# Kernel tuning notes

Measured on AMD Instinct MI355X. Metric: run time of the kernel, lower is better.

The kernel has to match this reference:

```python
"""Hybrid decoder layer with parallel head groups (Hymba-style) mixing two causal token mixers.

Each layer: pre-RMSNorm -> ONE combined input projection whose columns are partitioned into
  * head group A: MoBA block-sparse softmax attention (8 heads x 64, QK-norm, T5 relative bias,
    learned top-3 past-block choice + own causal block, gathered keys/values) with a SiLU gate path
  * head group B: gated DeltaNet (4 heads x 128, short causal depthwise conv on q/k/v, L2-normed q/k,
    per-head decay, chunked delta rule) with gated per-head RMSNorm output
Branch outputs are concatenated over head groups -> ONE output projection -> residual add.

Inputs:  x (BATCH, SEQ, D_MODEL) float32 plus learned parameters.
Output:  (BATCH, SEQ, D_MODEL).
"""
import math
import jax, jax.numpy as jnp
from jax import lax

D_MODEL = 1024
BATCH = 4
SEQ = 8192
DEPTH = 1

ATTN_HEADS = 8
ATTN_HEAD_DIM = 64
ATTN_WIDTH = ATTN_HEADS * ATTN_HEAD_DIM
MOBA_BLOCK = 256
MOBA_TOPK = 3
MOBA_Q_BLOCK = 64
REL_BUCKETS = 32
REL_MAX_DISTANCE = 128
DN_HEADS = 4
DN_HEAD_K = 128
DN_HEAD_V = 128
DN_QK_WIDTH = DN_HEADS * DN_HEAD_K
DN_V_WIDTH = DN_HEADS * DN_HEAD_V
DN_CONV_WIDTH = 4
DN_CONV_CH = 2 * DN_QK_WIDTH + DN_V_WIDTH
DN_CHUNK = 64
D_MIX = ATTN_WIDTH + DN_V_WIDTH
IN_COLS = 4 * ATTN_WIDTH + DN_CONV_CH + DN_V_WIDTH + 2 * DN_HEADS
EPS = 1e-6


def rms_norm(x, w):
    xf = x.astype(jnp.float32)
    y = xf * lax.rsqrt(jnp.mean(xf * xf, axis=-1, keepdims=True) + EPS)
    return (y * w.astype(jnp.float32)).astype(x.dtype)


def l2_norm(x):
    xf = x.astype(jnp.float32)
    return xf * lax.rsqrt(jnp.sum(xf * xf, axis=-1, keepdims=True) + EPS)


def t5_bucket(dist):
    """Unidirectional T5 bucket of distance (query_pos - key_pos >= 0)."""
    n = jnp.maximum(dist, 0)
    max_exact = REL_BUCKETS // 2
    nf = jnp.maximum(n, 1).astype(jnp.float32)
    large = max_exact + (jnp.log(nf / max_exact) / math.log(REL_MAX_DISTANCE / max_exact)
                         * (REL_BUCKETS - max_exact)).astype(jnp.int32)
    large = jnp.minimum(large, REL_BUCKETS - 1)
    return jnp.where(n < max_exact, n, large)


def causal_depthwise_conv(u, w):
    k_w, ch = w.shape
    return lax.conv_general_dilated(u, w[:, None, :], window_strides=(1,), padding=[(k_w - 1, 0)],
                                    dimension_numbers=('NWC', 'WIO', 'NWC'), feature_group_count=ch)


def moba_attention(q, k, v, rel_bias):
    """q, k, v: [B, H, S, D] (QK-normed). Each query attends to its own block (causal) plus the
    top-3 fully-past blocks scored by q . mean(k over block); selected blocks are gathered."""
    B, H, S, D = q.shape
    nb = -(-S // MOBA_BLOCK)
    s_pad = nb * MOBA_BLOCK
    padw = ((0, 0), (0, 0), (0, s_pad - S), (0, 0))
    q, k, v = jnp.pad(q, padw), jnp.pad(k, padw), jnp.pad(v, padw)
    k_blocks = k.reshape(B, H, nb, MOBA_BLOCK, D)
    v_blocks = v.reshape(B, H, nb, MOBA_BLOCK, D)
    n_gate = max(nb, MOBA_TOPK)
    k_mean = jnp.mean(k_blocks.astype(jnp.float32), axis=3)
    k_mean = jnp.pad(k_mean, ((0, 0), (0, 0), (0, n_gate - nb), (0, 0)))
    scale = D ** -0.5
    b_ix = jnp.arange(B)[:, None, None, None]
    h_ix = jnp.arange(H)[None, :, None, None]
    blk_ar = jnp.arange(MOBA_BLOCK)
    nqb = s_pad // MOBA_Q_BLOCK
    q_sweep = jnp.moveaxis(q.reshape(B, H, nqb, MOBA_Q_BLOCK, D), 2, 0)

    def one_query_block(args):
        qb, q_blk = args
        q_pos = qb * MOBA_Q_BLOCK + jnp.arange(MOBA_Q_BLOCK)
        own = (qb * MOBA_Q_BLOCK) // MOBA_BLOCK
        gate = jnp.einsum('bhqd,bhnd->bhqn', q_blk.astype(jnp.float32), k_mean)
        gate = jnp.where(jnp.arange(n_gate) < own, gate, -jnp.inf)
        _, idx = lax.top_k(gate, MOBA_TOPK)
        valid = idx < own
        idx = jnp.minimum(idx, nb - 1)
        k_sel = k_blocks[b_ix, h_ix, idx]
        v_sel = v_blocks[b_ix, h_ix, idx]
        s_sel = jnp.einsum('bhqd,bhqsjd->bhqsj', q_blk, k_sel).astype(jnp.float32) * scale
        dist_sel = q_pos[None, None, :, None, None] - (idx[..., None] * MOBA_BLOCK + blk_ar)
        s_sel = s_sel + rel_bias[t5_bucket(dist_sel), h_ix[..., None]]
        s_sel = jnp.where(valid[..., None], s_sel, -jnp.inf)
        k_own = lax.dynamic_index_in_dim(k_blocks, own, axis=2, keepdims=False)
        v_own = lax.dynamic_index_in_dim(v_blocks, own, axis=2, keepdims=False)
        dist_own = q_pos[:, None] - (own * MOBA_BLOCK + blk_ar)[None, :]
        s_own = (jnp.einsum('bhqd,bhjd->bhqj', q_blk, k_own).astype(jnp.float32) * scale
                 + jnp.moveaxis(rel_bias[t5_bucket(dist_own)], -1, 0))
        s_own = jnp.where(dist_own >= 0, s_own, -jnp.inf)
        logits = jnp.concatenate([s_own, s_sel.reshape(B, H, MOBA_Q_BLOCK, MOBA_TOPK * MOBA_BLOCK)], axis=-1)
        p = jax.nn.softmax(logits, axis=-1).astype(v.dtype)
        p_own = p[..., :MOBA_BLOCK]
        p_sel = p[..., MOBA_BLOCK:].reshape(B, H, MOBA_Q_BLOCK, MOBA_TOPK, MOBA_BLOCK)
        return (jnp.einsum('bhqj,bhjd->bhqd', p_own, v_own)
                + jnp.einsum('bhqsj,bhqsjd->bhqd', p_sel, v_sel))

    out = lax.map(one_query_block, (jnp.arange(nqb), q_sweep))
    out = jnp.moveaxis(out, 0, 2).reshape(B, H, s_pad, D)
    return out[:, :, :S]


def gated_delta_rule_chunked(q, k, v, g, beta):
    """S_t = a_t S_{t-1} (I - b_t k_t k_t^T) + b_t k_t v_t^T (state as k->v map), o_t = S_t^T q_t.
    q, k: [B,H,S,DK] L2-normed; v: [B,H,S,DV]; g: [B,H,S] log decay; beta: [B,H,S]. float32."""
    B, H, S, DK = q.shape
    DV = v.shape[-1]
    C = DN_CHUNK
    n = S // C
    q = (q * DK ** -0.5).reshape(B, H, n, C, DK)
    k = k.reshape(B, H, n, C, DK)
    v = v.reshape(B, H, n, C, DV)
    beta = beta.reshape(B, H, n, C)
    g = jnp.cumsum(g.reshape(B, H, n, C), axis=-1)
    incl = jnp.tril(jnp.ones((C, C), dtype=bool))
    strict = jnp.tril(jnp.ones((C, C), dtype=bool), k=-1)
    diff = g[..., :, None] - g[..., None, :]
    decay = jnp.where(incl, jnp.exp(jnp.where(incl, diff, 0.0)), 0.0)
    kb = k * beta[..., None]
    lmat = jnp.where(strict, jnp.einsum('bhnid,bhnjd->bhnij', kb, k) * decay, 0.0)
    amat = lmat + jnp.eye(C, dtype=jnp.float32)
    u = lax.linalg.triangular_solve(amat, v * beta[..., None], left_side=True, lower=True, unit_diagonal=True)
    w = lax.linalg.triangular_solve(amat, kb * jnp.exp(g)[..., None], left_side=True, lower=True, unit_diagonal=True)
    a_intra = jnp.einsum('bhnid,bhnjd->bhnij', q, k) * decay
    q_dec = q * jnp.exp(g)[..., None]
    k_dec = k * jnp.exp(g[..., -1:] - g)[..., None]
    g_last = jnp.exp(g[..., -1])

    def step(state, xs):
        q_i, a_i, w_i, u_i, k_i, gl_i = xs
        v_new = u_i - jnp.einsum('bhcd,bhde->bhce', w_i, state)
        o_i = jnp.einsum('bhcd,bhde->bhce', q_i, state) + jnp.einsum('bhcj,bhje->bhce', a_i, v_new)
        state = state * gl_i[..., None, None] + jnp.einsum('bhcd,bhce->bhde', k_i, v_new)
        return state, o_i

    xs = (jnp.moveaxis(q_dec, 2, 0), jnp.moveaxis(a_intra, 2, 0), jnp.moveaxis(w, 2, 0),
          jnp.moveaxis(u, 2, 0), jnp.moveaxis(k_dec, 2, 0), jnp.moveaxis(g_last, 2, 0))
    _, o = lax.scan(step, jnp.zeros((B, H, DK, DV), jnp.float32), xs)
    return jnp.moveaxis(o, 0, 2).reshape(B, H, S, DV)


def setup_inputs(seed: int = 0) -> dict:
    key = jax.random.key(seed)
    ks = jax.random.split(key, 12)
    f32 = jnp.float32
    x = jax.random.normal(ks[0], (BATCH, SEQ, D_MODEL), f32)
    rel_bias = 0.5 * jax.random.normal(ks[1], (REL_BUCKETS, ATTN_HEADS), f32)
    norm_w = 1.0 + 0.02 * jax.random.normal(ks[2], (DEPTH, D_MODEL), f32)
    w_in = jax.random.normal(ks[3], (DEPTH, D_MODEL, IN_COLS), f32) * D_MODEL ** -0.5
    q_norm_w = 1.0 + 0.02 * jax.random.normal(ks[4], (DEPTH, ATTN_HEAD_DIM), f32)
    k_norm_w = 1.0 + 0.02 * jax.random.normal(ks[5], (DEPTH, ATTN_HEAD_DIM), f32)
    conv_w = jax.random.normal(ks[6], (DEPTH, DN_CONV_WIDTH, DN_CONV_CH), f32) * DN_CONV_WIDTH ** -0.5
    a_log = jnp.log(jax.random.uniform(ks[7], (DEPTH, DN_HEADS), f32, minval=1.0, maxval=16.0))
    dt = jnp.exp(jax.random.uniform(ks[8], (DEPTH, DN_HEADS), f32,
                                    minval=math.log(1e-3), maxval=math.log(1e-1)))
    dt_bias = dt + jnp.log(-jnp.expm1(-dt))
    dn_norm_w = 1.0 + 0.02 * jax.random.normal(ks[9], (DEPTH, DN_HEAD_V), f32)
    w_out = jax.random.normal(ks[10], (DEPTH, D_MIX, D_MODEL), f32) * D_MIX ** -0.5
    return {"x": x, "rel_bias": rel_bias, "norm_w": norm_w, "w_in": w_in,
            "q_norm_w": q_norm_w, "k_norm_w": k_norm_w, "conv_w": conv_w,
            "a_log": a_log, "dt_bias": dt_bias, "dn_norm_w": dn_norm_w, "w_out": w_out}


def reference(x, rel_bias, norm_w, w_in, q_norm_w, k_norm_w, conv_w, a_log, dt_bias, dn_norm_w, w_out):
    B, S, _ = x.shape
    splits = [ATTN_WIDTH, 2 * ATTN_WIDTH, 3 * ATTN_WIDTH, 4 * ATTN_WIDTH,
              4 * ATTN_WIDTH + DN_CONV_CH, 4 * ATTN_WIDTH + DN_CONV_CH + DN_V_WIDTH,
              4 * ATTN_WIDTH + DN_CONV_CH + DN_V_WIDTH + DN_HEADS]
    for layer in range(DEPTH):
        h = rms_norm(x, norm_w[layer])
        proj = jnp.einsum('bsd,dc->bsc', h, w_in[layer])
        q_a, k_a, v_a, z_a, qkv_dn, z_dn, b_dn, a_dn = jnp.split(proj, splits, axis=-1)

        heads_a = lambda t: t.reshape(B, S, ATTN_HEADS, ATTN_HEAD_DIM).transpose(0, 2, 1, 3)
        qa = rms_norm(heads_a(q_a), q_norm_w[layer])
        ka = rms_norm(heads_a(k_a), k_norm_w[layer])
        va = heads_a(v_a)
        o_a = moba_attention(qa, ka, va, rel_bias)
        o_a = o_a.transpose(0, 2, 1, 3).reshape(B, S, ATTN_WIDTH)
        y_a = o_a * jax.nn.silu(z_a)

        qkv_dn = jax.nn.silu(causal_depthwise_conv(qkv_dn, conv_w[layer]))
        q_d, k_d, v_d = jnp.split(qkv_dn, [DN_QK_WIDTH, 2 * DN_QK_WIDTH], axis=-1)
        q_d = l2_norm(q_d.reshape(B, S, DN_HEADS, DN_HEAD_K)).transpose(0, 2, 1, 3)
        k_d = l2_norm(k_d.reshape(B, S, DN_HEADS, DN_HEAD_K)).transpose(0, 2, 1, 3)
        v_d = v_d.reshape(B, S, DN_HEADS, DN_HEAD_V).transpose(0, 2, 1, 3).astype(jnp.float32)
        beta = jax.nn.sigmoid(b_dn.astype(jnp.float32)).transpose(0, 2, 1)
        g = (-jnp.exp(a_log[layer].astype(jnp.float32))
             * jax.nn.softplus(a_dn.astype(jnp.float32) + dt_bias[layer].astype(jnp.float32))).transpose(0, 2, 1)
        o_d = gated_delta_rule_chunked(q_d, k_d, v_d, g, beta)
        o_d = o_d.transpose(0, 2, 1, 3).astype(x.dtype)
        o_d = rms_norm(o_d, dn_norm_w[layer]).reshape(B, S, DN_V_WIDTH)
        y_d = o_d * jax.nn.silu(z_dn)

        y = jnp.concatenate([y_a, y_d], axis=-1)
        x = x + jnp.einsum('bsc,cd->bsd', y, w_out[layer])
    return x
```

## Files before the change

### kernel.hip

```cpp
#include <hip/hip_runtime.h>
#include <stdint.h>
#include <math.h>
#include <cstdio>

typedef unsigned short bf16_t;
typedef short bf16x8 __attribute__((ext_vector_type(8)));
typedef float f32x4 __attribute__((ext_vector_type(4)));
typedef unsigned u32x4 __attribute__((ext_vector_type(4)));

constexpr int NB = 4, SEQ = 8192, DM = 1024, MTOK = NB * SEQ;
constexpr int AH = 8, AD = 64, AW = 512, NBLK = 32;
constexpr int DH = 4, DKH = 128, NCOL = 4104, DCONV = 1536;
constexpr float EPS = 1e-6f;
constexpr float LOG2E = 1.4426950408889634f;
constexpr float QSCALE = 0.125f * LOG2E;

constexpr size_t MiB = 1u << 20;
constexpr size_t WS_CTL = 0, CTL_BYTES = 1 * MiB;
constexpr size_t WS_KMEAN = 512 * 1024;
constexpr size_t WS_WT1 = 1 * MiB;
constexpr size_t WS_WT2 = 9 * MiB;
constexpr size_t WS_BETA = 11 * MiB;
constexpr size_t WS_GDEC = 11 * MiB + 512 * 1024;
constexpr size_t WS_QA = 12 * MiB, WS_KA = 44 * MiB, WS_VA = 76 * MiB;
constexpr size_t WS_ZA = 108 * MiB, WS_ZD = 140 * MiB;
constexpr size_t WS_QKVD = 172 * MiB;
constexpr size_t WS_QD = 268 * MiB, WS_KD = 300 * MiB, WS_VD = 332 * MiB;
constexpr size_t WS_REC = 268 * MiB;
constexpr size_t WS_GLB = 256 * 1024;
constexpr size_t WS_Y = 412 * MiB;
constexpr size_t WS_END = 476 * MiB;
constexpr size_t OUT_OD = 64 * MiB;

__device__ __forceinline__ unsigned short f2bf(float f) { unsigned u = __float_as_uint(f); return (unsigned short)((u + 0x7fffu + ((u >> 16) & 1u)) >> 16); }
__device__ __forceinline__ float bf2f(unsigned short u) { return __uint_as_float(((unsigned)u) << 16); }
__device__ __forceinline__ float wave_sum(float v) {
#pragma unroll
    for (int o = 1; o < 64; o <<= 1) v += __shfl_xor(v, o);
    return v;
}
__device__ __forceinline__ float silu_f(float x) { return x / (1.0f + __expf(-x)); }
__host__ __device__ __forceinline__ int wt1_logical(int p) { const int pn = p >> 8, t = p & 255, bj = t >> 7, wc = (t >> 5) & 3, i = t & 31; return 256 * pn + 64 * wc + 32 * bj + i; }
__host__ __device__ __forceinline__ int wt1_physical(int c) { const int pn = c >> 8, wc = (c >> 6) & 3, bj = (c >> 5) & 1, i = c & 31; return 256 * pn + 128 * bj + 32 * wc + i; }

__device__ __forceinline__ void wt_tile(const float* W, int ldw, bf16_t* WT, int kb, int pb, bool perm, float* lds, int tid) {
#pragma unroll 4
    for (int i = 0; i < 16; ++i) { const int kk = i * 4 + (tid >> 6), pp = tid & 63, p = pb * 64 + pp; const int c = perm ? wt1_logical(p) : p;
        lds[kk * 65 + pp] = W[(size_t)(kb * 64 + kk) * ldw + c]; }
    __syncthreads();
#pragma unroll 4
    for (int i = 0; i < 16; ++i) { const int pp = i * 4 + (tid >> 6), kk = tid & 63;
        WT[(size_t)(pb * 64 + pp) * 1024 + kb * 64 + kk] = f2bf(lds[kk * 65 + pp]); }
    __syncthreads();
}
__global__ void __launch_bounds__(256) k_wt(const float* w_in, const float* w_out, bf16_t* WT1, bf16_t* WT2) {
    __shared__ float lds[64 * 65];
    const int tid = threadIdx.x;
    for (int it = blockIdx.x; it < 1024 + 256; it += gridDim.x) {
        if (it < 1024) wt_tile(w_in, NCOL, WT1, it & 15, it >> 4, true, lds, tid);
        else { const int r = it - 1024; wt_tile(w_out, DM, WT2, r & 15, r >> 4, false, lds, tid); }
    }
}

__global__ void __launch_bounds__(256) k_rows(const float* x, const float* norm_w, const float* w_in, const float* a_log, const float* dt_bias,
                                              bf16_t* HN, float* BETA, float* GDEC) {
    __shared__ float w8[1024 * 8];
    const int tid = threadIdx.x, lane = tid & 63, wave = tid >> 6;
    for (int i = tid; i < 1024 * 8; i += 256) w8[i] = w_in[(size_t)(i >> 3) * NCOL + 4096 + (i & 7)];
    __syncthreads();
    f32x4 nw[4];
#pragma unroll
    for (int j = 0; j < 4; ++j) nw[j] = ((const f32x4*)norm_w)[lane + 64 * j];
    const int gw = blockIdx.x * 4 + wave, ngw = gridDim.x * 4;
    for (int row = gw; row < MTOK; row += ngw) {
        const f32x4* xr = (const f32x4*)(x + (size_t)row * DM) + lane;
        f32x4 v[4]; float ss = 0.f;
#pragma unroll
        for (int j = 0; j < 4; ++j) { v[j] = xr[64 * j]; ss += v[j][0] * v[j][0] + v[j][1] * v[j][1] + v[j][2] * v[j][2] + v[j][3] * v[j][3]; }
        ss = wave_sum(ss);
        const float rstd = 1.0f / sqrtf(ss * (1.0f / DM) + EPS);
        float d[8];
#pragma unroll
        for (int c = 0; c < 8; ++c) d[c] = 0.f;
#pragma unroll
        for (int j = 0; j < 4; ++j) {
            f32x4 h = v[j] * rstd * nw[j];
            unsigned lo = (unsigned)f2bf(h[0]) | ((unsigned)f2bf(h[1]) << 16), hi = (unsigned)f2bf(h[2]) | ((unsigned)f2bf(h[3]) << 16);
            *(uint2*)(HN + (size_t)row * DM + 4 * (lane + 64 * j)) = make_uint2(lo, hi);
#pragma unroll
            for (int e = 0; e < 4; ++e) { const float* wr = w8 + (4 * (lane + 64 * j) + e) * 8;
#pragma unroll
                for (int c = 0; c < 8; ++c) d[c] += h[e] * wr[c]; }
        }
#pragma unroll
        for (int c = 0; c < 8; ++c) d[c] = wave_sum(d[c]);
        if (lane < 4) {
            const int hh = lane; float bd = d[0], ad = d[4];
            if (hh == 1) { bd = d[1]; ad = d[5]; } else if (hh == 2) { bd = d[2]; ad = d[6]; } else if (hh == 3) { bd = d[3]; ad = d[7]; }
            const float beta = 1.0f / (1.0f + expf(-bd));
            const float z = ad + dt_bias[hh];
            const float sp = fmaxf(z, 0.f) + log1pf(expf(-fabsf(z)));
            const float g = -expf(a_log[hh]) * sp;
            const int b = row / SEQ, s = row % SEQ;
            BETA[(size_t)(b * DH + hh) * SEQ + s] = beta; GDEC[(size_t)(b * DH + hh) * SEQ + s] = g;
        }
    }
}

struct G1Out { bf16_t *QA, *KA, *VA, *ZA, *ZD, *QKVD; float* KMEAN; const float *qnw, *knw; };
__global__ void __launch_bounds__(256) k_gemm1(const bf16_t* HN, const bf16_t* WT1, G1Out o) {
    const int tid = threadIdx.x, lane = tid & 63, wave = tid >> 6, fr = lane & 15, fq = lane >> 4;
    const int rt = blockIdx.x >> 4, gq = blockIdx.x & 15, cg = gq * 4 + wave;
    f32x4 acc[2][4];
#pragma unroll
    for (int m = 0; m < 2; ++m)
#pragma unroll
        for (int n = 0; n < 4; ++n) acc[m][n] = (f32x4){0.f, 0.f, 0.f, 0.f};
    const bf16_t* ap[2]; const bf16_t* bp[4];
#pragma unroll
    for (int m = 0; m < 2; ++m) ap[m] = HN + (size_t)(rt * 32 + m * 16 + fr) * DM + 8 * fq;
#pragma unroll
    for (int n = 0; n < 4; ++n) bp[n] = WT1 + (size_t)wt1_physical(cg * 64 + n * 16 + fr) * DM + 8 * fq;
    for (int k0 = 0; k0 < DM; k0 += 32) {
        bf16x8 a[2], b[4];
#pragma unroll
        for (int m = 0; m < 2; ++m) a[m] = *(const bf16x8*)(ap[m] + k0);
#pragma unroll
        for (int n = 0; n < 4; ++n) b[n] = *(const bf16x8*)(bp[n] + k0);
#pragma unroll
        for (int m = 0; m < 2; ++m)
#pragma unroll
            for (int n = 0; n < 4; ++n) acc[m][n] = __builtin_amdgcn_mfma_f32_16x16x32_bf16(a[m], b[n], acc[m][n], 0, 0, 0);
    }
    const int row_base = rt * 32, b_ = row_base / SEQ;
    if (cg < 16) {
        const bool isq = cg < 8; const int head = cg & 7; const float* nwp = isq ? o.qnw : o.knw;
        float nwv[4];
#pragma unroll
        for (int n = 0; n < 4; ++n) nwv[n] = nwp[n * 16 + fr];
        float ksum[4] = {0.f, 0.f, 0.f, 0.f};
#pragma unroll
        for (int m = 0; m < 2; ++m)
#pragma unroll
            for (int r = 0; r < 4; ++r) {
                float ss = 0.f;
#pragma unroll
                for (int n = 0; n < 4; ++n) ss += acc[m][n][r] * acc[m][n][r];
                ss += __shfl_xor(ss, 1); ss += __shfl_xor(ss, 2); ss += __shfl_xor(ss, 4); ss += __shfl_xor(ss, 8);
                const float rs = 1.0f / sqrtf(ss * (1.0f / 64.0f) + EPS);
                const int row = row_base + m * 16 + fq * 4 + r, s = row % SEQ;
                bf16_t* dst = (isq ? o.QA : o.KA) + ((size_t)(b_ * AH + head) * SEQ + s) * AD;
#pragma unroll
                for (int n = 0; n < 4; ++n) { const float val = acc[m][n][r] * rs * nwv[n]; ksum[n] += val; dst[n * 16 + fr] = f2bf(isq ? val * QSCALE : val); }
            }
        if (!isq) {
            const int blk = (row_base % SEQ) >> 8;
#pragma unroll
            for (int n = 0; n < 4; ++n) { float t = ksum[n]; t += __shfl_xor(t, 16); t += __shfl_xor(t, 32);
                if (fq == 0) atomicAdd(o.KMEAN + ((size_t)(b_ * AH + head) * NBLK + blk) * AD + n * 16 + fr, t * (1.0f / 256.0f)); }
        }
    } else {
#pragma unroll
        for (int m = 0; m < 2; ++m)
#pragma unroll
            for (int r = 0; r < 4; ++r) {
                const int row = row_base + m * 16 + fq * 4 + r, s = row % SEQ;
#pragma unroll
                for (int n = 0; n < 4; ++n) {
                    const int c = cg * 64 + n * 16 + fr; const float val = acc[m][n][r];
                    if (c < 1536) { const int head = (c - 1024) >> 6; o.VA[((size_t)(b_ * AH + head) * SEQ + s) * AD + (c & 63)] = f2bf(val); }
                    else if (c < 2048) o.ZA[(size_t)row * AW + (c - 1536)] = f2bf(silu_f(val));
                    else if (c < 3584) o.QKVD[(size_t)row * DCONV + (c - 2048)] = f2bf(val);
                    else o.ZD[(size_t)row * AW + (c - 3584)] = f2bf(silu_f(val));
                }
            }
    }
}

__global__ void __launch_bounds__(256) k_gemm2(const bf16_t* Y, const bf16_t* WT2, const float* x, float* out) {
    const int tid = threadIdx.x, lane = tid & 63, wave = tid >> 6, fr = lane & 15, fq = lane >> 4;
    const int rt = blockIdx.x >> 2, gq = blockIdx.x & 3, cg = gq * 4 + wave;
    f32x4 acc[2][4];
#pragma unroll
    for (int m = 0; m < 2; ++m)
#pragma unroll
        for (int n = 0; n < 4; ++n) acc[m][n] = (f32x4){0.f, 0.f, 0.f, 0.f};
    const bf16_t* ap[2]; const bf16_t* bp[4];
#pragma unroll
    for (int m = 0; m < 2; ++m) ap[m] = Y + (size_t)(rt * 32 + m * 16 + fr) * DM + 8 * fq;
#pragma unroll
    for (int n = 0; n < 4; ++n) bp[n] = WT2 + (size_t)(cg * 64 + n * 16 + fr) * DM + 8 * fq;
    for (int k0 = 0; k0 < DM; k0 += 32) {
        bf16x8 a[2], b[4];
#pragma unroll
        for (int m = 0; m < 2; ++m) a[m] = *(const bf16x8*)(ap[m] + k0);
#pragma unroll
        for (int n = 0; n < 4; ++n) b[n] = *(const bf16x8*)(bp[n] + k0);
#pragma unroll
        for (int m = 0; m < 2; ++m)
#pragma unroll
            for (int n = 0; n < 4; ++n) acc[m][n] = __builtin_amdgcn_mfma_f32_16x16x32_bf16(a[m], b[n], acc[m][n], 0, 0, 0);
    }
#pragma unroll
    for (int m = 0; m < 2; ++m)
#pragma unroll
        for (int r = 0; r < 4; ++r) {
            const size_t row = rt * 32 + m * 16 + fq * 4 + r;
#pragma unroll
            for (int n = 0; n < 4; ++n) { const size_t idx = row * DM + cg * 64 + n * 16 + fr; out[idx] = x[idx] + acc[m][n][r]; }
        }
}

__global__ void __launch_bounds__(256) k_dn_prep(const bf16_t* QKVD, const float* conv_w, bf16_t* QD, bf16_t* KD, bf16_t* VD) {
    const int tid = threadIdx.x, lane = tid & 63, wave = tid >> 6;
    const int gw = blockIdx.x * 4 + wave, ngw = gridDim.x * 4;
    for (int it = gw; it < MTOK * DH; it += ngw) {
        const int row = it >> 2, hh = it & 3, b = row / SEQ, s = row % SEQ;
        float val[3][2];
#pragma unroll
        for (int part = 0; part < 3; ++part)
#pragma unroll
            for (int e = 0; e < 2; ++e) {
                const int cc = part * 512 + hh * 128 + lane + 64 * e; float a = 0.f;
#pragma unroll
                for (int j = 0; j < 4; ++j) { const int sj = s - 3 + j; if (sj >= 0) a += conv_w[j * DCONV + cc] * bf2f(QKVD[(size_t)(row - 3 + j) * DCONV + cc]); }
                val[part][e] = silu_f(a);
            }
        float sq = wave_sum(val[0][0] * val[0][0] + val[0][1] * val[0][1]);
        float sk = wave_sum(val[1][0] * val[1][0] + val[1][1] * val[1][1]);
        const float rq = (1.0f / sqrtf(sq + EPS)) * 0.08838834764831845f, rk = 1.0f / sqrtf(sk + EPS);
        const size_t base = ((size_t)(b * DH + hh) * SEQ + s) * DKH;
#pragma unroll
        for (int e = 0; e < 2; ++e) { QD[base + lane + 64 * e] = f2bf(val[0][e] * rq); KD[base + lane + 64 * e] = f2bf(val[1][e] * rk); VD[base + lane + 64 * e] = f2bf(val[2][e]); }
    }
}
__global__ void __launch_bounds__(128) k_dn_seq(const bf16_t* QD, const bf16_t* KD, const bf16_t* VD, const float* BETA, const float* GDEC, float* OD) {
    __shared__ __attribute__((aligned(16))) float kq[2][256];
    const int e = threadIdx.x, bh = blockIdx.x, b = bh >> 2, hh = bh & 3;
    float S[128];
#pragma unroll
    for (int d = 0; d < 128; ++d) S[d] = 0.f;
    const size_t base = (size_t)bh * SEQ * DKH;
    float kn = bf2f(KD[base + e]), qn = bf2f(QD[base + e]), vn_ = bf2f(VD[base + e]), gn = GDEC[(size_t)bh * SEQ], bn = BETA[(size_t)bh * SEQ];
    for (int t = 0; t < SEQ; ++t) {
        float* buf = kq[t & 1];
        buf[e] = kn; buf[128 + e] = qn;
        const float vt = vn_, alpha = __expf(gn), beta = bn;
        if (t + 1 < SEQ) { const size_t nx = base + (size_t)(t + 1) * DKH + e; kn = bf2f(KD[nx]); qn = bf2f(QD[nx]); vn_ = bf2f(VD[nx]); gn = GDEC[(size_t)bh * SEQ + t + 1]; bn = BETA[(size_t)bh * SEQ + t + 1]; }
        __syncthreads();
        float ks = 0.f;
#pragma unroll
        for (int d = 0; d < 128; d += 4) { const f32x4 k4 = *(const f32x4*)(buf + d); ks += k4[0] * S[d] + k4[1] * S[d + 1] + k4[2] * S[d + 2] + k4[3] * S[d + 3]; }
        const float vnew = beta * (vt - alpha * ks);
        float o = 0.f;
#pragma unroll
        for (int d = 0; d < 128; d += 4) { const f32x4 k4 = *(const f32x4*)(buf + d), q4 = *(const f32x4*)(buf + 128 + d);
#pragma unroll
            for (int i = 0; i < 4; ++i) { S[d + i] = alpha * S[d + i] + k4[i] * vnew; o += q4[i] * S[d + i]; } }
        OD[((size_t)b * SEQ + t) * AW + hh * 128 + e] = o;
    }
}

__device__ __forceinline__ int t5_bucket_dev(int n) {
    if (n < 16) return n;
    int bkt = 16;
    bkt += (n >= 19) + (n >= 21) + (n >= 24) + (n >= 27) + (n >= 31) + (n >= 35) + (n >= 40) + (n >= 46) + (n >= 52) + (n >= 59) + (n >= 67) + (n >= 77) + (n >= 87) + (n >= 99) + (n >= 113);
    return bkt;
}
__global__ void __launch_bounds__(256) k_attn(const bf16_t* QA, const bf16_t* KA, const bf16_t* VA, const float* KMEAN, const float* rel_bias,
                                              const float* qnw, const float* knw, const bf16_t* ZA, bf16_t* Y) {
    __shared__ float qs_all[4][64];
    __shared__ float bias_all[4][32];
    const int tid = threadIdx.x, lane = tid & 63, wave = tid >> 6;
    float* qs = qs_all[wave]; float* bt = bias_all[wave];
    const int gq = blockIdx.x * 4 + wave;
    const int bh = gq / SEQ, s = gq % SEQ, h = bh & 7, b = bh >> 3, own = s >> 8;
    float mq = fabsf(qnw[lane]), mk = fabsf(knw[lane]), mb = (lane < 32) ? rel_bias[lane * AH + h] : -1e30f;
#pragma unroll
    for (int o = 1; o < 64; o <<= 1) { mq = fmaxf(mq, __shfl_xor(mq, o)); mk = fmaxf(mk, __shfl_xor(mk, o)); mb = fmaxf(mb, __shfl_xor(mb, o)); }
    const float mref = (8.0f * mq * mk + mb) * LOG2E;
    qs[lane] = bf2f(QA[(size_t)gq * AD + lane]);
    if (lane < 32) bt[lane] = rel_bias[lane * AH + h] * LOG2E;
    __syncthreads();
    float gate = -INFINITY;
    if (lane < own) { const float* km = KMEAN + ((size_t)bh * NBLK + lane) * AD; float a = 0.f;
        for (int d = 0; d < 64; ++d) a += qs[d] * km[d];
        gate = a; }
    unsigned selmask = 0u;
    for (int r = 0; r < 3; ++r) {
        float bv = gate; int bi = lane;
#pragma unroll
        for (int o = 1; o < 64; o <<= 1) { const float ov = __shfl_xor(bv, o); const int oi = __shfl_xor(bi, o); if (ov > bv || (ov == bv && oi < bi)) { bv = ov; bi = oi; } }
        if (bv > -INFINITY) { selmask |= 1u << bi; if (lane == bi) gate = -INFINITY; }
    }
    selmask |= 1u << own;
    float l = 0.f, oacc = 0.f;
    const bf16_t* Kb = KA + (size_t)bh * SEQ * AD; const bf16_t* Vb = VA + (size_t)bh * SEQ * AD;
    for (int j = 0; j <= own; ++j) {
        if (!((selmask >> j) & 1u)) continue;
        for (int t4 = 0; t4 < 4; ++t4) {
            const int kpos = j * 256 + t4 * 64 + lane;
            const bf16_t* kr = Kb + (size_t)kpos * AD; float sc = 0.f;
#pragma unroll
            for (int c = 0; c < 8; ++c) { const bf16x8 kv = *(const bf16x8*)(kr + c * 8);
#pragma unroll
                for (int i = 0; i < 8; ++i) sc += qs[c * 8 + i] * bf2f((unsigned short)kv[i]); }
            const int dist = s - kpos; float p = 0.f;
            if (dist >= 0) p = exp2f(sc + bt[t5_bucket_dev(dist)] - mref);
            l += p;
            const bf16_t* vr = Vb + (size_t)(j * 256 + t4 * 64) * AD + lane;
#pragma unroll 8
            for (int k = 0; k < 64; ++k) oacc += __shfl(p, k) * bf2f(vr[(size_t)k * AD]);
        }
    }
    l = wave_sum(l);
    const size_t tok = (size_t)b * SEQ + s;
    const float yv = (oacc / l) * bf2f(ZA[tok * AW + h * 64 + lane]);
    Y[tok * DM + h * 64 + lane] = f2bf(yv);
}

__global__ void __launch_bounds__(256) k_ycomb(const float* OD, const float* dnw, const bf16_t* ZD, bf16_t* Y) {
    const int tid = threadIdx.x, lane = tid & 63, wave = tid >> 6;
    const int gw = blockIdx.x * 4 + wave, ngw = gridDim.x * 4;
    for (int it = gw; it < MTOK * DH; it += ngw) {
        const int row = it >> 2, hh = it & 3;
        const float a0 = OD[(size_t)row * AW + hh * 128 + lane], a1 = OD[(size_t)row * AW + hh * 128 + 64 + lane];
        const float ss = wave_sum(a0 * a0 + a1 * a1);
        const float rs = 1.0f / sqrtf(ss * (1.0f / 128.0f) + EPS);
        Y[(size_t)row * DM + 512 + hh * 128 + lane] = f2bf(a0 * rs * dnw[lane] * bf2f(ZD[(size_t)row * AW + hh * 128 + lane]));
        Y[(size_t)row * DM + 512 + hh * 128 + 64 + lane] = f2bf(a1 * rs * dnw[64 + lane] * bf2f(ZD[(size_t)row * AW + hh * 128 + 64 + lane]));
    }
}


#define CBAR_ALL() do{ asm volatile("s_waitcnt vmcnt(0) lgkmcnt(0)":::"memory"); __builtin_amdgcn_s_barrier(); asm volatile("":::"memory"); }while(0)
#define CBAR_LDS() do{ asm volatile("s_waitcnt lgkmcnt(0)":::"memory"); __builtin_amdgcn_s_barrier(); asm volatile("":::"memory"); }while(0)
namespace pg8 {
#define PG8_LAS __attribute__((address_space(3)))
constexpr int BM = 256, BK = 64, HALF = 128, HTB = HALF * BK * 2  , STAGE_BYTES = 8 * HTB, NXCD = 8, WGM = 8;

__host__ __device__ __forceinline__ int lds_byte(int r, int c) { const int st = (r >> 4) * 2 + (c >> 5), rr = r & 15, cc = c & 31, ob = rr * 64 + cc * 2; return st * 1024 + (ob ^ (((ob >> 9) & 1) << 5)); }
__host__ __device__ __forceinline__ void stage_rc(int b, int& R, int& C) { const int st = b / 1024, sb = b % 1024, swz = sb ^ (((sb >> 9) & 1) << 5); R = (st >> 1) * 16 + swz / 64; C = (st & 1) * 32 + (swz % 64) / 2; }
__host__ __device__ __forceinline__ int perm32(int rho) { const int n = rho >> 4, i = rho & 15; return 8 * (i >> 2) + 4 * n + (i & 3); }

struct Unit { int pm, pn; };
struct Gemm { const bf16_t* A; const bf16_t* Bt; int M, N, K; };

struct StaticOrder {
    int nM, nN, nwg, G, c;
    __host__ __device__ void init(int M, int N, int G_, int c_) { nM = M / BM; nN = N / BM; nwg = nM * nN; G = G_; c = c_; }
    __host__ __device__ bool next(int i, Unit& u) const {
        const long L = (long)i * G + c; if (L >= nwg) return false;
        int wgid = (int)L; { const int q = nwg / NXCD, r = nwg % NXCD, xcd = wgid % NXCD, off = wgid / NXCD; wgid = (xcd < r ? xcd * (q + 1) : r * (q + 1) + (xcd - r) * q) + off; }
        const int nig = WGM * nN, gid = wgid / nig, fm = gid * WGM, gsz = (nM - fm) < WGM ? (nM - fm) : WGM;
        u.pm = fm + ((wgid % nig) % gsz); u.pn = (wgid % nig) / gsz; return true;
    }
    __device__ __forceinline__ void a_ready(const Unit&) const {}
    __device__ __forceinline__ void done(const Unit&) const {}
};

__device__ __forceinline__ unsigned cvt_pk_bf16(float lo, float hi) { unsigned r; asm volatile("v_cvt_pk_bf16_f32 %0, %1, %2" : "=v"(r) : "v"(lo), "v"(hi)); return r; }
typedef float f32x2 __attribute__((ext_vector_type(2)));
template <class Epi, class Sched, bool ALIGN_EPI = false, bool SP2 = false>
__device__ __forceinline__ void gemm_phase(PG8_LAS unsigned char* lds, const Gemm g, const Sched& S, const Epi& E) {
    const int tid = threadIdx.x, wid = __builtin_amdgcn_readfirstlane(tid >> 6), lane = tid & 63, wr = wid >> 2, wc = wid & 3, fr = lane & 15, fq = lane >> 4;
    const int K = g.K, nt = K / BK;
    unsigned voffA[2], voffB[2];
#pragma unroll
    for (int i = 0; i < 2; ++i) { int R, C; stage_rc(tid * 16 + i * 8192, R, C); const int Rb = Epi::PERM ? ((R & ~31) + perm32(R & 31)) : R;
        voffA[i] = (unsigned)(R * K + C) * 2u; voffB[i] = (unsigned)(Rb * K + C) * 2u; }
    const size_t kstep = (size_t)(BK * 2);
    const size_t hstep = (size_t)HALF * K * 2;
    const size_t tstep = 2 * hstep;
    const unsigned ldsw = (unsigned)wid * 1024u;
    const int aoff = lds_byte(wr * 64 + fr, fq * 8), boff = lds_byte(wc * 32 + fr, fq * 8);
#define PG8_SA(b, h) (((b) * 2 + (h)) * HTB)
#define PG8_SB(b, h) ((4 + (b) * 2 + (h)) * HTB)
#define PG8_STAGE(bufoff, gbase, voff) do { _Pragma("unroll") for (int _i = 0; _i < 2; ++_i) \
        __builtin_amdgcn_global_load_lds((const unsigned*)((const char*)(gbase) + (voff)[_i]), (PG8_LAS unsigned*)(lds + (bufoff) + ldsw + _i * 8192), 16, 0, 0); } while (0)
#define PG8_LDA(dst, b, h) do { _Pragma("unroll") for (int m = 0; m < 4; ++m) _Pragma("unroll") for (int k = 0; k < 2; ++k) dst[m][k] = *(const PG8_LAS bf16x8*)(lds + PG8_SA(b, h) + aoff + m * 2048 + k * 1024); } while (0)
#define PG8_LDB(dst, b, h) do { _Pragma("unroll") for (int n = 0; n < 2; ++n) _Pragma("unroll") for (int k = 0; k < 2; ++k) dst[n][k] = *(const PG8_LAS bf16x8*)(lds + PG8_SB(b, h) + boff + n * 2048 + k * 1024); } while (0)
#define PG8_MMA(ai, bj, At, Bt) do { __builtin_amdgcn_s_setprio(1); _Pragma("unroll") for (int m = 0; m < 4; ++m) _Pragma("unroll") for (int n = 0; n < 2; ++n) _Pragma("unroll") for (int k = 0; k < 2; ++k) \
        acc[ai][bj][m][n] = __builtin_amdgcn_mfma_f32_16x16x32_bf16(Bt[n][k], At[m][k], acc[ai][bj][m][n], 0, 0, 0); __builtin_amdgcn_s_setprio(0); } while (0)
#define PG8_WAIT_V(n) asm volatile("s_waitcnt vmcnt(" #n ")" ::: "memory")
#define PG8_WAIT_L(n) asm volatile("s_waitcnt lgkmcnt(" #n ")" ::: "memory")
#define PG8_BAR __builtin_amdgcn_s_barrier()
#define PG8_SCHED __builtin_amdgcn_sched_barrier(0)
    Unit cur, nxt; int ui = 0;
    if (!S.next(0, cur)) return;
    f32x4 acc[2][2][4][2];
#pragma unroll
    for (int a = 0; a < 2; ++a)
#pragma unroll
        for (int b = 0; b < 2; ++b)
#pragma unroll
            for (int m = 0; m < 4; ++m)
#pragma unroll
                for (int n = 0; n < 2; ++n) acc[a][b][m][n] = (f32x4){0.f, 0.f, 0.f, 0.f};
    bf16x8 At[4][2], B0[2][2], B1[2][2];
    const char* cA = (const char*)g.A + (size_t)cur.pm * tstep; const char* cB = (const char*)g.Bt + (size_t)cur.pn * tstep;
    S.a_ready(cur);
    if constexpr (SP2) {
        PG8_STAGE(PG8_SB(0, 0), cB, voffB); PG8_STAGE(PG8_SB(0, 1), cB + hstep, voffB); PG8_STAGE(PG8_SA(0, 0), cA, voffA); PG8_STAGE(PG8_SA(0, 1), cA + hstep, voffA);
        if (wr == 1) PG8_BAR;
        PG8_WAIT_V(2); PG8_BAR;
        PG8_STAGE(PG8_SB(1, 0), cB + kstep, voffB); PG8_STAGE(PG8_SA(1, 0), cA + kstep, voffA); PG8_STAGE(PG8_SB(1, 1), cB + hstep + kstep, voffB);
        PG8_WAIT_V(6); PG8_BAR;
    } else {
        PG8_STAGE(PG8_SB(0, 0), cB, voffB); PG8_STAGE(PG8_SA(0, 0), cA, voffA); PG8_STAGE(PG8_SB(0, 1), cB + hstep, voffB); PG8_STAGE(PG8_SA(0, 1), cA + hstep, voffA);
        if (wr == 1) PG8_BAR;
        PG8_WAIT_V(4); PG8_BAR;
        PG8_STAGE(PG8_SB(1, 0), cB + kstep, voffB); PG8_STAGE(PG8_SA(1, 0), cA + kstep, voffA); PG8_STAGE(PG8_SB(1, 1), cB + hstep + kstep, voffB);
        PG8_WAIT_V(6); PG8_BAR;
    }
    for (;;) {
        const bool has_next = S.next(ui + 1, nxt);
        const char* nA = has_next ? (const char*)g.A + (size_t)nxt.pm * tstep : cA; const char* nB = has_next ? (const char*)g.Bt + (size_t)nxt.pn * tstep : cB;
        for (int t = 0; t < nt; t += 2) {
            const bool last = (t == nt - 2);
            const char* a1 = cA + (size_t)(t + 1) * kstep;
            const char* a2 = last ? nA : cA + (size_t)(t + 2) * kstep; const char* b2 = last ? nB : cB + (size_t)(t + 2) * kstep;
            const char* a3 = a2 + kstep; const char* b3 = b2 + kstep;
            if (last && has_next) S.a_ready(nxt);
            if constexpr (SP2) {
            PG8_LDB(B0, 0, 0); PG8_LDB(B1, 0, 1); PG8_SCHED; PG8_LDA(At, 0, 0); PG8_STAGE(PG8_SA(1, 1), a1 + hstep, voffA);
            PG8_WAIT_V(8); PG8_WAIT_L(0); PG8_BAR; PG8_MMA(0, 0, At, B0); PG8_MMA(0, 1, At, B1); PG8_BAR; PG8_SCHED;
            PG8_LDA(At, 0, 1); PG8_STAGE(PG8_SB(0, 0), b2, voffB); PG8_STAGE(PG8_SB(0, 1), b2 + hstep, voffB); PG8_STAGE(PG8_SA(0, 0), a2, voffA);
            PG8_WAIT_V(8); PG8_WAIT_L(0); PG8_BAR; PG8_MMA(1, 0, At, B0); PG8_MMA(1, 1, At, B1); PG8_BAR; PG8_SCHED;
            PG8_LDB(B0, 1, 0); PG8_LDB(B1, 1, 1); PG8_SCHED; PG8_LDA(At, 1, 0); PG8_STAGE(PG8_SA(0, 1), a2 + hstep, voffA);
            PG8_WAIT_V(8); PG8_WAIT_L(0); PG8_BAR; PG8_MMA(0, 0, At, B0); PG8_MMA(0, 1, At, B1); PG8_BAR; PG8_SCHED;
            PG8_LDA(At, 1, 1); PG8_STAGE(PG8_SB(1, 0), b3, voffB); PG8_STAGE(PG8_SB(1, 1), b3 + hstep, voffB); PG8_STAGE(PG8_SA(1, 0), a3, voffA);
            PG8_WAIT_V(8); PG8_WAIT_L(0); PG8_BAR; PG8_MMA(1, 0, At, B0); PG8_MMA(1, 1, At, B1); PG8_BAR; PG8_SCHED;
            } else {
            PG8_LDB(B0, 0, 0); PG8_SCHED; PG8_LDA(At, 0, 0); PG8_STAGE(PG8_SA(1, 1), a1 + hstep, voffA);
            PG8_WAIT_L(8); PG8_BAR; PG8_WAIT_L(0); PG8_MMA(0, 0, At, B0); PG8_BAR; PG8_SCHED;
            PG8_LDB(B1, 0, 1); PG8_STAGE(PG8_SB(0, 0), b2, voffB);
            PG8_BAR; PG8_WAIT_L(0); PG8_MMA(0, 1, At, B1); PG8_BAR;
            PG8_LDA(At, 0, 1); PG8_STAGE(PG8_SA(0, 0), a2, voffA);
            PG8_BAR; PG8_WAIT_L(0); PG8_MMA(1, 0, At, B0); PG8_BAR; PG8_SCHED;
            PG8_STAGE(PG8_SB(0, 1), b2 + hstep, voffB);
            PG8_WAIT_V(6); PG8_BAR; PG8_MMA(1, 1, At, B1); PG8_BAR;
            PG8_LDB(B0, 1, 0); PG8_SCHED; PG8_LDA(At, 1, 0); PG8_STAGE(PG8_SA(0, 1), a2 + hstep, voffA);
            PG8_WAIT_L(8); PG8_BAR; PG8_WAIT_L(0); PG8_MMA(0, 0, At, B0); PG8_BAR; PG8_SCHED;
            PG8_LDB(B1, 1, 1); PG8_STAGE(PG8_SB(1, 0), b3, voffB);
            PG8_BAR; PG8_WAIT_L(0); PG8_MMA(0, 1, At, B1); PG8_BAR;
            PG8_LDA(At, 1, 1); PG8_STAGE(PG8_SA(1, 0), a3, voffA);
            PG8_BAR; PG8_WAIT_L(0); PG8_MMA(1, 0, At, B0); PG8_BAR; PG8_SCHED;
            PG8_STAGE(PG8_SB(1, 1), b3 + hstep, voffB);
            PG8_WAIT_V(6); PG8_BAR; PG8_MMA(1, 1, At, B1); PG8_BAR;
            }
        }
        if constexpr (ALIGN_EPI) { if (wr == 0) PG8_BAR; }
        if constexpr (!Epi::AFTER_DRAIN) { E(acc, cur, wr, wc, fr, fq); S.done(cur); }
        if (!has_next) break;
#pragma unroll
        for (int a = 0; a < 2; ++a)
#pragma unroll
            for (int b = 0; b < 2; ++b)
#pragma unroll
                for (int m = 0; m < 4; ++m)
#pragma unroll
                    for (int n = 0; n < 2; ++n) acc[a][b][m][n] = (f32x4){0.f, 0.f, 0.f, 0.f};
        cur = nxt; cA = nA; cB = nB; ++ui;
        if constexpr (ALIGN_EPI) { if (wr == 1) PG8_BAR; }
    }
    PG8_WAIT_V(0);
    if constexpr (!ALIGN_EPI) { if (wr == 0) PG8_BAR; }
    PG8_BAR;
    if constexpr (Epi::AFTER_DRAIN) { E.fused(acc, cur, wr, wc, fr, fq, lds, wid, lane); S.done(cur); }
#undef PG8_SA
#undef PG8_SB
#undef PG8_STAGE
#undef PG8_LDA
#undef PG8_LDB
#undef PG8_MMA
#undef PG8_WAIT_V
#undef PG8_WAIT_L
#undef PG8_BAR
#undef PG8_SCHED
}
}

namespace pg8 {
__device__ __forceinline__ float fast_silu(float x) { return x * __builtin_amdgcn_rcpf(1.0f + __expf(-x)); }
struct EpiProj {
    static constexpr bool PERM = true, AFTER_DRAIN = false;
    bf16_t *QA, *KA, *VA, *ZA, *ZD, *QKVD; float* KMEAN; const float *qnw, *knw;
    __device__ __forceinline__ void operator()(const f32x4 (&acc)[2][2][4][2], const Unit& u, int wr, int wc, int fr, int fq) const {
        const int pn = u.pn, b = u.pm >> 5, blk = u.pm & 31;
        const int s0 = blk * 256 + wr * 64 + fr;
        const int row0 = u.pm * BM + wr * 64 + fr;
        if (pn < 4) {
            const bool isq = pn < 2; const int head = (pn & 1) * 4 + wc; const float* nwp = isq ? qnw : knw;
            f32x4 nw[2][2];
#pragma unroll
            for (int bj = 0; bj < 2; ++bj)
#pragma unroll
                for (int n = 0; n < 2; ++n) nw[bj][n] = *(const f32x4*)(nwp + 32 * bj + 8 * fq + 4 * n);
            f32x4 ksum[2][2];
#pragma unroll
            for (int bj = 0; bj < 2; ++bj)
#pragma unroll
                for (int n = 0; n < 2; ++n) ksum[bj][n] = (f32x4){0.f, 0.f, 0.f, 0.f};
            bf16_t* dbase = (isq ? QA : KA) + ((size_t)(b * 8 + head) * 8192) * 64 + 8 * fq;
            const float sc = isq ? 0.125f * 1.4426950408889634f : 1.0f;
#pragma unroll
            for (int ai = 0; ai < 2; ++ai)
#pragma unroll
                for (int m = 0; m < 4; ++m) {
                    float ss = 0.f;
#pragma unroll
                    for (int bj = 0; bj < 2; ++bj)
#pragma unroll
                        for (int n = 0; n < 2; ++n) { const f32x4 v = acc[ai][bj][m][n]; ss += (v[0] * v[0] + v[1] * v[1]) + (v[2] * v[2] + v[3] * v[3]); }
                    ss += __shfl_xor(ss, 16); ss += __shfl_xor(ss, 32);
                    const float rs = (1.0f / sqrtf(ss * (1.0f / 64.0f) + 1e-6f));
                    bf16_t* dst = dbase + (size_t)(s0 + ai * 128 + m * 16) * 64;
#pragma unroll
                    for (int bj = 0; bj < 2; ++bj) {
                        const f32x4 v0 = acc[ai][bj][m][0] * rs * nw[bj][0], v1 = acc[ai][bj][m][1] * rs * nw[bj][1];
                        ksum[bj][0] += v0; ksum[bj][1] += v1;
                        u32x4 w; w.x = cvt_pk_bf16(v0[0] * sc, v0[1] * sc); w.y = cvt_pk_bf16(v0[2] * sc, v0[3] * sc); w.z = cvt_pk_bf16(v1[0] * sc, v1[1] * sc); w.w = cvt_pk_bf16(v1[2] * sc, v1[3] * sc);
                        *(u32x4*)(dst + 32 * bj) = w;
                    }
                }
            if (!isq) {
                float* km = KMEAN + ((size_t)(b * 8 + head) * 32 + blk) * 64 + 8 * fq;
#pragma unroll
                for (int bj = 0; bj < 2; ++bj)
#pragma unroll
                    for (int n = 0; n < 2; ++n)
#pragma unroll
                        for (int e = 0; e < 4; ++e) {
                            float t = ksum[bj][n][e];
                            t += __shfl_xor(t, 1); t += __shfl_xor(t, 2); t += __shfl_xor(t, 4); t += __shfl_xor(t, 8);
                            if (fr == 0) atomicAdd(km + 32 * bj + 4 * n + e, t * (1.0f / 256.0f));
                        }
            }
        } else {
            bf16_t* dbase; size_t ld; int colb; bool act;
            if (pn < 6) { const int head = (pn - 4) * 4 + wc; dbase = VA + ((size_t)(b * 8 + head) * 8192 + blk * 256) * 64; ld = 64; colb = 0; act = false; }
            else if (pn < 8) { dbase = ZA + (size_t)(u.pm * BM) * 512; ld = 512; colb = (pn - 6) * 256 + wc * 64; act = true; }
            else if (pn < 14) { dbase = QKVD + (size_t)(u.pm * BM) * 1536; ld = 1536; colb = (pn - 8) * 256 + wc * 64; act = false; }
            else { dbase = ZD + (size_t)(u.pm * BM) * 512; ld = 512; colb = (pn - 14) * 256 + wc * 64; act = true; }
            const int rloc = wr * 64 + fr;
#pragma unroll
            for (int ai = 0; ai < 2; ++ai)
#pragma unroll
                for (int m = 0; m < 4; ++m) {
                    bf16_t* dst = dbase + (size_t)(rloc + ai * 128 + m * 16) * ld + colb + 8 * fq;
#pragma unroll
                    for (int bj = 0; bj < 2; ++bj) {
                        f32x4 v0 = acc[ai][bj][m][0], v1 = acc[ai][bj][m][1];
                        if (act) {
#pragma unroll
                            for (int e = 0; e < 4; ++e) { v0[e] = fast_silu(v0[e]); v1[e] = fast_silu(v1[e]); }
                        }
                        u32x4 w; w.x = cvt_pk_bf16(v0[0], v0[1]); w.y = cvt_pk_bf16(v0[2], v0[3]); w.z = cvt_pk_bf16(v1[0], v1[1]); w.w = cvt_pk_bf16(v1[2], v1[3]);
                        *(u32x4*)(dst + 32 * bj) = w;
                    }
                }
        }
        (void)row0;
    }
};
struct EpiOut {
    static constexpr bool PERM = false, AFTER_DRAIN = false;
    const float* X; float* O;
    __device__ __forceinline__ void operator()(const f32x4 (&acc)[2][2][4][2], const Unit& u, int wr, int wc, int fr, int fq) const {
        const int row0 = u.pm * BM + wr * 64 + fr, col0 = u.pn * BM + wc * 32 + 4 * fq;
#pragma unroll
        for (int ai = 0; ai < 2; ++ai)
#pragma unroll
            for (int m = 0; m < 4; ++m) { const size_t off = (size_t)(row0 + ai * HALF + m * 16) * 1024 + col0;
#pragma unroll
                for (int bj = 0; bj < 2; ++bj)
#pragma unroll
                    for (int n = 0; n < 2; ++n) { const f32x4 xv = *(const f32x4*)(X + off + bj * HALF + n * 16); *(f32x4*)(O + off + bj * HALF + n * 16) = xv + acc[ai][bj][m][n]; } }
    }
};
}

#define LAS __attribute__((address_space(3)))
constexpr int NWAVES = 8;
constexpr int RING_OFF = 0;
constexpr int LDS_BYTES = 163840;
constexpr int LDSCTL_OFF = LDS_BYTES - 1024, MISC_OFF = LDSCTL_OFF + 320;
constexpr int CW_BAR = 4096;

#define XB_TMO      128
#define XB_XCNT(j)  (256  + 64 * (j))
#define XB_XSUB(j)  (1280 + 64 * (j))
#define XB_XGEN(j)  (2304 + 64 * (j))
#define XB_TOP      3328
#define XB_TOPGEN   3392
#define XCD_BAR_WORDS 3456
#define XB_SPIN_CAP (1u << 18)
__device__ __forceinline__ unsigned xb_ld(unsigned* p)              { return __hip_atomic_load(p, __ATOMIC_RELAXED, __HIP_MEMORY_SCOPE_AGENT); }
__device__ __forceinline__ unsigned xb_add(unsigned* p, unsigned v) { return __hip_atomic_fetch_add(p, v, __ATOMIC_RELAXED, __HIP_MEMORY_SCOPE_AGENT); }
__device__ __forceinline__ unsigned xb_xcc_id() { return (unsigned)__builtin_amdgcn_s_getreg((3 << 11) | 20) & 0xFu; }
#define XB_SPIN(cond, bar) do { unsigned _sp = 0; while (cond) { __builtin_amdgcn_s_sleep(1); \
    if ((++_sp & 255u) == 0u) { if (xb_ld(&(bar)[XB_TMO])) break; if (_sp > XB_SPIN_CAP) { atomicAdd(&(bar)[XB_TMO], 1u); break; } } } } while (0)
struct XcdBarrier { unsigned* bar; unsigned x; volatile LAS unsigned* st; };
__device__ __forceinline__ XcdBarrier xcd_barrier_post(unsigned* bar, volatile LAS unsigned* st) {
    XcdBarrier b; b.bar = bar; b.x = xb_xcc_id(); b.st = st;
    if (threadIdx.x == 0) (void)xb_add(&bar[XB_XCNT(b.x)], 1u);
    return b;
}
__device__ __forceinline__ void xcd_barrier_complete(unsigned* bar, unsigned x, unsigned& nloc, unsigned& nx) {
    const unsigned G = gridDim.x * gridDim.y * gridDim.z;
    unsigned sum, cnt, mine, sp = 0u;
    for (;;) {
        sum = 0u; cnt = 0u; mine = 0u;
#pragma unroll
        for (unsigned j = 0; j < 16; ++j) { const unsigned c = xb_ld(&bar[XB_XCNT(j)]); sum += c; cnt += (c > 0u) ? 1u : 0u; mine = (j == x) ? c : mine; }
        if (sum == G) break;
        __builtin_amdgcn_s_sleep(1);
        if ((++sp & 255u) == 0u) { if (xb_ld(&bar[XB_TMO])) break; if (sp > XB_SPIN_CAP) { atomicAdd(&bar[XB_TMO], 1u); break; } }
    }
    nloc = mine > 0u ? mine : 1u; nx = cnt > 0u ? cnt : 1u;
}
__device__ __forceinline__ void xcd_barrier(const XcdBarrier& b) {
    asm volatile("s_waitcnt vmcnt(0)" ::: "memory");
    __syncthreads();
    if (threadIdx.x == 0) {
        unsigned* bar = b.bar;
        __builtin_amdgcn_s_waitcnt(0);
        unsigned nloc = b.st[0], nx = b.st[1];
        if (nloc == 0u) { xcd_barrier_complete(bar, b.x, nloc, nx); b.st[0] = nloc; b.st[1] = nx; }
        const unsigned old = xb_add(&bar[XB_XSUB(b.x)], 1u);
        const unsigned gen = old / nloc;
        if (old + 1u == (gen + 1u) * nloc) {
            __builtin_amdgcn_fence(__ATOMIC_RELEASE, "agent");
            asm volatile("s_waitcnt vmcnt(0)" ::: "memory");
            const unsigned og = xb_add(&bar[XB_TOP], 1u);
            const unsigned tg = og / nx;
            if (og + 1u == (tg + 1u) * nx) xb_add(&bar[XB_TOPGEN], 1u);
            else XB_SPIN(xb_ld(&bar[XB_TOPGEN]) == tg, bar);
            __builtin_amdgcn_fence(__ATOMIC_ACQUIRE, "agent");
            xb_add(&bar[XB_XGEN(b.x)], 1u);
            asm volatile("s_waitcnt vmcnt(0)" ::: "memory");
        } else {
            XB_SPIN(xb_ld(&bar[XB_XGEN(b.x)]) == gen, bar);
            __builtin_amdgcn_fence(__ATOMIC_ACQUIRE, "agent");
            asm volatile("s_waitcnt vmcnt(0)" ::: "memory");
        }
    }
    __syncthreads();
}

struct Ptrs {
    const float *x, *rel_bias, *norm_w, *w_in, *qnw, *knw, *conv_w, *a_log, *dt_bias, *dnw, *w_out;
    float* out; bf16_t* HN; bf16_t *WT1, *WT2; float *BETA, *GDEC, *KMEAN; bf16_t *QA, *KA, *VA, *ZA, *ZD, *QKVD, *QD, *KD, *VD; float* OD; bf16_t* Y; unsigned* ctl; unsigned char* REC; float* GLB; unsigned* SEL; unsigned short* LIST; float* LP; bf16_t* OPART;
};
__host__ __device__ inline Ptrs make_ptrs(void* const* d_in, void* d_out, unsigned char* ws) {
    Ptrs p;
    p.x = (const float*)d_in[0]; p.rel_bias = (const float*)d_in[1]; p.norm_w = (const float*)d_in[2]; p.w_in = (const float*)d_in[3]; p.qnw = (const float*)d_in[4]; p.knw = (const float*)d_in[5];
    p.conv_w = (const float*)d_in[6]; p.a_log = (const float*)d_in[7]; p.dt_bias = (const float*)d_in[8]; p.dnw = (const float*)d_in[9]; p.w_out = (const float*)d_in[10];
    p.out = (float*)d_out; p.HN = (bf16_t*)d_out;
    p.WT1 = (bf16_t*)(ws + WS_WT1); p.WT2 = (bf16_t*)(ws + WS_WT2); p.BETA = (float*)(ws + WS_BETA); p.GDEC = (float*)(ws + WS_GDEC); p.KMEAN = (float*)(ws + WS_KMEAN);
    p.QA = (bf16_t*)(ws + WS_QA); p.KA = (bf16_t*)(ws + WS_KA); p.VA = (bf16_t*)(ws + WS_VA); p.ZA = (bf16_t*)(ws + WS_ZA); p.ZD = (bf16_t*)(ws + WS_ZD); p.QKVD = (bf16_t*)(ws + WS_QKVD);
    p.QD = (bf16_t*)(ws + WS_QD); p.KD = (bf16_t*)(ws + WS_KD); p.VD = (bf16_t*)(ws + WS_VD); p.OD = (float*)((unsigned char*)d_out + OUT_OD); p.Y = (bf16_t*)(ws + WS_Y); p.ctl = (unsigned*)(ws + WS_CTL); p.REC = ws + WS_REC; p.GLB = (float*)(ws + WS_GLB);
    { unsigned char* o8 = (unsigned char*)d_out; p.SEL = (unsigned*)o8; p.LIST = (unsigned short*)(o8 + 1 * MiB); p.LP = (float*)(o8 + 17 * MiB); p.OPART = (bf16_t*)(o8 + 21 * MiB); }
    return p;
}


namespace dn {
using f32x16=__attribute__((ext_vector_type(16)))float;
typedef unsigned u32x2v __attribute__((ext_vector_type(2)));
constexpr int REC_NW=0, REC_QD=16384, REC_KT=32768, REC_AI=49152, REC_U=57344, REC_BYTES=73728;
constexpr int CH=64;
__device__ __forceinline__ int crow(int r,int hi){return (r&3)+8*(r>>2)+4*hi;}
typedef float f32x2_t __attribute__((ext_vector_type(2))); typedef __bf16 bf16x2_t __attribute__((ext_vector_type(2)));
__device__ __forceinline__ unsigned cvtpk(float lo,float hi){f32x2_t v={lo,hi};bf16x2_t b=__builtin_convertvector(v,bf16x2_t);return __builtin_bit_cast(unsigned,b);}
__device__ __forceinline__ float bflo(unsigned w){return __uint_as_float(w<<16);}
__device__ __forceinline__ float bfhi(unsigned w){return __uint_as_float(w&0xffff0000u);}
#define DN_MFMA32(a,b,c) __builtin_amdgcn_mfma_f32_32x32x16_bf16((a),(b),(c),0,0,0)
#define DN_MFMA4(a,b,c) __builtin_amdgcn_mfma_f32_16x16x4f32((a),(b),(c),0,0,0)
#define DN_BAR() CBAR_ALL()
__device__ __forceinline__ void st16_wt(void*p,u32x4 v){ asm volatile("global_store_dwordx4 %0, %1, off sc1\n\ts_nop 1"::"v"(p),"v"(v):"memory"); }
__device__ __forceinline__ void st8_wt(void*p,unsigned lo,unsigned hi){ __hip_atomic_store((unsigned long long*)p,((unsigned long long)hi<<32)|lo,__ATOMIC_RELAXED,__HIP_MEMORY_SCOPE_AGENT); }

constexpr int P_QI=0, P_KI=16384, P_XT=32768, XT_LD=68, P_LF=P_XT+256*XT_LD*4, LF_LD=68, P_DF=P_LF+64*LF_LD*4, DF_LD=20, P_GC=P_DF+4*16*DF_LD*4, P_EG=P_GC+256, P_EKD=P_EG+256, P_BETA=P_EKD+256, P_END=P_BETA+256;
static_assert(P_END<=131072,"prep LDS");

__device__ __forceinline__ void prep_chunk(int c,const bf16_t*QKVD,const float*conv_w,const float*BETA,const float*GDEC,unsigned char*rec,float*GLB,unsigned*flags,LAS unsigned char*lds){
  const int tid=threadIdx.x; int lane=tid&63; asm volatile("":"+v"(lane));
  const int wid=__builtin_amdgcn_readfirstlane(tid>>6);
  const int bh=c>>7,n=c&127,b=bh>>2,h=bh&3,s0=n*CH; const size_t tok0=(size_t)b*SEQ+s0;
  LAS float*GC=(LAS float*)(lds+P_GC); LAS float*EG=(LAS float*)(lds+P_EG); LAS float*EKD=(LAS float*)(lds+P_EKD); LAS float*BT=(LAS float*)(lds+P_BETA);
  LAS float*XT=(LAS float*)(lds+P_XT); LAS float*LF=(LAS float*)(lds+P_LF); LAS float*DF=(LAS float*)(lds+P_DF);
  if(wid==0){
    float g=GDEC[(size_t)bh*SEQ+s0+lane];
    #pragma unroll
    for(int o=1;o<64;o<<=1){ const float t=__shfl_up(g,o); if(lane>=o)g+=t; }
    const float gl=__shfl(g,63);
    GC[lane]=g; EG[lane]=__expf(g); EKD[lane]=__expf(gl-g); BT[lane]=BETA[(size_t)bh*SEQ+s0+lane];
    if(lane==63)__hip_atomic_store(GLB+c,__expf(g),__ATOMIC_RELAXED,__HIP_MEMORY_SCOPE_AGENT);
  }
  DN_BAR();
  {
    float cw[3][4][2];
    #pragma unroll
    for(int p=0;p<3;++p)
      #pragma unroll
      for(int j=0;j<4;++j){ const float2 w2=*(const float2*)(conv_w+j*DCONV+p*512+h*128+2*lane); cw[p][j][0]=w2.x; cw[p][j][1]=w2.y; }
    unsigned xr[3][11];
    #pragma unroll
    for(int rr=0;rr<11;++rr){ const int sp=s0+8*wid-3+rr;
      #pragma unroll
      for(int p=0;p<3;++p) xr[p][rr]=(sp>=0)?*(const unsigned*)(QKVD+(tok0+8*wid-3+rr)*DCONV+p*512+h*128+2*lane):0u; }
    #pragma unroll
    for(int i=0;i<8;++i){
      const int pos=8*wid+i;
      float v[3][2];
      #pragma unroll
      for(int p=0;p<3;++p){ float a0=0.f,a1=0.f;
        #pragma unroll
        for(int j=0;j<4;++j){ a0+=cw[p][j][0]*bflo(xr[p][i+j]); a1+=cw[p][j][1]*bfhi(xr[p][i+j]); }
        v[p][0]=a0*__builtin_amdgcn_rcpf(1.0f+__expf(-a0)); v[p][1]=a1*__builtin_amdgcn_rcpf(1.0f+__expf(-a1)); }
      const float sq=wave_sum(v[0][0]*v[0][0]+v[0][1]*v[0][1]), sk=wave_sum(v[1][0]*v[1][0]+v[1][1]*v[1][1]);
      const float rq=(1.0f/sqrtf(sq+EPS))*0.08838834764831845f, rk=1.0f/sqrtf(sk+EPS);
      const float q0=v[0][0]*rq,q1=v[0][1]*rq,k0=v[1][0]*rk,k1=v[1][1]*rk;
      const int ch=2*lane; const int off=((ch>>3)*64+pos)*16+(ch&7)*2;
      *(LAS unsigned*)(lds+P_QI+off)=cvtpk(q0,q1);
      *(LAS unsigned*)(lds+P_KI+off)=cvtpk(k0,k1);
      const float bt=BT[pos], be=bt*EG[pos];
      XT[(ch)*XT_LD+pos]=v[2][0]*bt; XT[(ch+1)*XT_LD+pos]=v[2][1]*bt;
      XT[(128+ch)*XT_LD+pos]=k0*be; XT[(128+ch+1)*XT_LD+pos]=k1*be;
    }
  }
  DN_BAR();
  {
    const int r32=lane&31,hi=lane>>5;
    if(wid<6){
      const int kind=wid/3, w3=wid%3;
      const int ta=(kind==0)?(w3==0?0:1):(w3==2?1:0);
      const int tb=(kind==0)?(w3==2?1:0):(w3==0?0:1);
      const LAS unsigned char*Ab=lds+P_KI+(32*ta+r32)*16+hi*1024;
      const LAS unsigned char*Bb=lds+(kind==0?P_KI:P_QI)+(32*tb+r32)*16+hi*1024;
      f32x16 acc=f32x16{};
      #pragma unroll
      for(int ks=0;ks<8;++ks){ const bf16x8 a=*(const LAS bf16x8*)(Ab+ks*2048), bb=*(const LAS bf16x8*)(Bb+ks*2048); acc=DN_MFMA32(a,bb,acc); }
      if(kind==0){
        const int j=32*tb+r32; const float gj=GC[j];
        #pragma unroll
        for(int r=0;r<16;++r){ const int i=32*ta+crow(r,0)+4*hi; const float val=(j<i)?BT[i]*acc[r]*__expf(GC[i]-gj):0.f; LF[i*LF_LD+j]=val; }
      } else {
        const int i=32*tb+r32; const float gi=GC[i];
        float o_[16];
        #pragma unroll
        for(int r=0;r<16;++r){ const int j=32*ta+crow(r,0)+4*hi; o_[r]=(j<=i)?acc[r]*__expf(gi-GC[j]):0.f; }
        #pragma unroll
        for(int s=0;s<2;++s){ u32x4 w; w.x=cvtpk(o_[8*s],o_[8*s+1]); w.y=cvtpk(o_[8*s+2],o_[8*s+3]); w.z=cvtpk(o_[8*s+4],o_[8*s+5]); w.w=cvtpk(o_[8*s+6],o_[8*s+7]);
          st16_wt(rec+REC_AI+((tb*4+2*ta+s)*64+lane)*16,w); }
      }
    } else {
      if(wid==6){
        #pragma unroll 4
        for(int f=0;f<16;++f){ const int i2=f>>3,ks=f&7,pos=32*i2+r32; const float e=EG[pos];
          const u32x2v lo=*(const LAS u32x2v*)(lds+P_QI+((2*ks)*64+pos)*16+8*hi), hi2=*(const LAS u32x2v*)(lds+P_QI+((2*ks+1)*64+pos)*16+8*hi);
          u32x4 w; w.x=cvtpk(bflo(lo.x)*e,bfhi(lo.x)*e); w.y=cvtpk(bflo(lo.y)*e,bfhi(lo.y)*e); w.z=cvtpk(bflo(hi2.x)*e,bfhi(hi2.x)*e); w.w=cvtpk(bflo(hi2.y)*e,bfhi(hi2.y)*e);
          st16_wt(rec+REC_QD+(f*64+lane)*16,w); }
      } else {
        #pragma unroll 2
        for(int f=0;f<16;++f){ const int t=f>>2,ks=f&3,dk=32*t+r32; const LAS unsigned short*kp=(const LAS unsigned short*)(lds+P_KI+(dk>>3)*1024+(dk&7)*2);
          float x[8];
          #pragma unroll
          for(int j=0;j<8;++j){ const int pos=16*ks+8*(j>>2)+4*hi+(j&3); x[j]=__uint_as_float(((unsigned)kp[pos*8])<<16)*EKD[pos]; }
          u32x4 w; w.x=cvtpk(x[0],x[1]); w.y=cvtpk(x[2],x[3]); w.z=cvtpk(x[4],x[5]); w.w=cvtpk(x[6],x[7]);
          st16_wt(rec+REC_KT+(f*64+lane)*16,w); }
      }
    }
  }
  DN_BAR();
  if(wid==0){
    const int bb=lane>>4,j=lane&15; float t[16];
    #pragma unroll
    for(int i=0;i<16;++i){ float s=(i==j)?1.0f:0.0f;
      #pragma unroll
      for(int m=0;m<i;++m) s-=LF[(16*bb+i)*LF_LD+16*bb+m]*t[m];
      t[i]=s; DF[(bb*16+i)*DF_LD+j]=s; }
  }
  DN_BAR();
  {
    const int cl=lane&15,g=lane>>4;
    #pragma unroll 1
    for(int cc=0;cc<2;++cc){
      const int ct=2*wid+cc, col=16*ct+cl;
      f32x4 Y[4];
      #pragma unroll
      for(int bb=0;bb<4;++bb){
        f32x4 acc=*(const LAS f32x4*)(XT+col*XT_LD+16*bb+4*g);
        #pragma unroll
        for(int c2=0;c2<bb;++c2){ const f32x4 La=*(const LAS f32x4*)(LF+(16*bb+cl)*LF_LD+16*c2+4*g);
          #pragma unroll
          for(int r=0;r<4;++r) acc=DN_MFMA4(-La[r],Y[c2][r],acc); }
        const f32x4 Da=*(const LAS f32x4*)(DF+(bb*16+cl)*DF_LD+4*g);
        f32x4 z=(f32x4){0.f,0.f,0.f,0.f};
        #pragma unroll
        for(int r=0;r<4;++r) z=DN_MFMA4(Da[r],acc[r],z);
        Y[bb]=z;
      }
      if(ct<8){
        const int dv=col,c4=dv>>5,r32=dv&31;
        #pragma unroll
        for(int bb=0;bb<4;++bb){ const int i2=bb>>1,rh=bb&1,hi2=g&1;
          st8_wt(rec+REC_U+((((c4*2+i2)*2+rh)*64+hi2*32+r32)*8+4*(g>>1))*2,cvtpk(Y[bb][0],Y[bb][1]),cvtpk(Y[bb][2],Y[bb][3])); }
      } else {
        const int kt=ct-8;
        #pragma unroll
        for(int bb=0;bb<4;++bb){
          f32x4 zt=(f32x4){0.f,0.f,0.f,0.f};
          #pragma unroll
          for(int r=0;r<4;++r) zt=DN_MFMA4(Y[bb][r],(cl==4*g+r)?-1.0f:0.0f,zt);
          const int pos=16*bb+cl,i2=pos>>5,r32=pos&31,hi2=g&1;
          st8_wt(rec+REC_NW+(((i2*8+kt)*64+hi2*32+r32)*8+4*(g>>1))*2,cvtpk(zt[0],zt[1]),cvtpk(zt[2],zt[3])); }
      }
    }
  }
  DN_BAR();
  if(threadIdx.x==0)__hip_atomic_store(flags+c,1u,__ATOMIC_RELAXED,__HIP_MEMORY_SCOPE_AGENT);
  CBAR_LDS();
}

__device__ __forceinline__ void glds16(const void*gsrc,unsigned lds_dst){unsigned keep;
  asm volatile("s_mov_b32 %0, m0\n\ts_mov_b32 m0, %2\n\ts_nop 0\n\tglobal_load_lds_dwordx4 %1, off\n\ts_mov_b32 m0, %0":"=&s"(keep):"v"(gsrc),"s"(lds_dst):"memory");}
__device__ __forceinline__ void glds4(const void*gsrc,unsigned lds_dst){unsigned keep;
  asm volatile("s_mov_b32 %0, m0\n\ts_mov_b32 m0, %2\n\ts_nop 0\n\tglobal_load_lds_dword %1, off\n\ts_mov_b32 m0, %0":"=&s"(keep):"v"(gsrc),"s"(lds_dst):"memory");}
__device__ __forceinline__ bf16x8 pack8(const f32x16&x,int s){ u32x4 p; p.x=cvtpk(x[8*s],x[8*s+1]); p.y=cvtpk(x[8*s+2],x[8*s+3]); p.z=cvtpk(x[8*s+4],x[8*s+5]); p.w=cvtpk(x[8*s+6],x[8*s+7]); return __builtin_bit_cast(bf16x8,p); }

__device__ __forceinline__ void scan_wait_batch(const unsigned*rdy,int bh,int m0){
  if((threadIdx.x>>6)==4){
    const int l_=threadIdx.x&63; unsigned sp=0u;
    for(;;){ unsigned ok=1u; if(l_<16)ok=__hip_atomic_load(rdy+bh*128+m0+l_,__ATOMIC_RELAXED,__HIP_MEMORY_SCOPE_AGENT);
      if(__all(ok!=0u))break; __builtin_amdgcn_s_sleep(8); if(++sp>(1u<<17))break; }
    __builtin_amdgcn_fence(__ATOMIC_ACQUIRE,"agent"); asm volatile("s_waitcnt vmcnt(0)":::"memory");
  }
  CBAR_LDS();
}
constexpr int SC_RING=2*REC_U, SC_STG=SC_RING, STG_LD=80, SC_SSQ=SC_STG+4*64*STG_LD, SC_DNW=SC_SSQ+2*4*64*4, SC_TCH=SC_DNW+512, SC_END=SC_TCH+1024;
static_assert(SC_END<=160*1024-1024,"scan LDS");
__device__ __forceinline__ void scan_head(int bh,const unsigned char*REC,const float*GLB,const float*dnw,const bf16_t*ZD,bf16_t*Y,const unsigned*rdy,char*shm,int flags){
  const int tid=threadIdx.x; int lane=tid&63; asm volatile("":"+v"(lane));
  const int wid=__builtin_amdgcn_readfirstlane(tid>>6);
  const int b=bh>>2,h=bh&3;
  const unsigned lds0=(unsigned)(uintptr_t)shm;
  const LAS unsigned char*ldsb=(const LAS unsigned char*)shm;
  const unsigned char*recb=REC+(size_t)bh*128*REC_BYTES;
  if(tid<128)((LAS float*)(ldsb+SC_DNW))[tid]=dnw[tid];
  scan_wait_batch(rdy,bh,0);
  if(wid>=4){
    const int lw=wid-4;
    #define DN_FILL(nn,bufoff) do{ const unsigned char*src_=recb+(size_t)(nn)*REC_BYTES+lane*16; \
      _Pragma("unroll") for(int p=0;p<14;++p) glds16(src_+(lw+4*p)*1024,(unsigned)__builtin_amdgcn_readfirstlane(lds0+(bufoff)+(lw+4*p)*1024)); }while(0)
    if(!(flags&4)){ DN_FILL(0,0); }
    DN_BAR();
    for(int n=0;n<128;++n){
      if(((n+1)&15)==0&&n+1<128)scan_wait_batch(rdy,bh,n+1);
      if(n+1<128&&!(flags&4)){ DN_FILL(n+1,((n+1)&1)*REC_U); }
      DN_BAR();
    }
    #undef DN_FILL
  } else if(flags&8){
    asm volatile("s_waitcnt lgkmcnt(0)\n\ts_barrier":::"memory");
    for(int n=0;n<128;++n){ if(((n+1)&15)==0&&n+1<128)scan_wait_batch(rdy,bh,n+1); asm volatile("s_waitcnt lgkmcnt(0)\n\ts_barrier":::"memory"); }
  } else {
    const int c4=wid,r32=lane&31,hi=lane>>5;
    f32x16 S[4];
    #pragma unroll
    for(int t=0;t<4;++t)S[t]=f32x16{};
    f32x16 ao[2]; ao[0]=f32x16{}; ao[1]=f32x16{};
    LAS unsigned char*stg=(LAS unsigned char*)(ldsb+SC_STG)+c4*64*STG_LD;
    LAS float*ssq=(LAS float*)(ldsb+SC_SSQ);
    const LAS float*dnl=(const LAS float*)(ldsb+SC_DNW)+32*c4+4*hi;
    const size_t tokb=(size_t)b*SEQ;
    const int rrow=lane>>2,rch=lane&3;
    const bf16_t*zdp=ZD+(tokb+rrow)*AW+h*128+32*c4+8*rch; bf16_t*yp=Y+(tokb+rrow)*DM+512+h*128+32*c4+8*rch;
    const unsigned char*up=recb+REC_U+(size_t)(c4*4)*1024+lane*16;
    u32x4 un[4],zn[4];
    #pragma unroll
    for(int q=0;q<4;++q){ un[q]=*(const u32x4*)(up+q*1024); zn[q]=*(const u32x4*)(zdp+(size_t)(16*q)*AW); }
    float gl_next=__hip_atomic_load(GLB+bh*128,__ATOMIC_RELAXED,__HIP_MEMORY_SCOPE_AGENT);
    asm volatile("s_waitcnt lgkmcnt(0)\n\ts_barrier":::"memory");
    for(int n=0;n<=128;++n){
      if(n>0){
        const LAS float*sq=ssq+((n-1)&1)*256;
        #pragma unroll
        for(int i2=0;i2<2;++i2){
          const int pos=32*i2+r32;
          const float tot=(sq[pos]+sq[64+pos])+(sq[128+pos]+sq[192+pos]);
          const float rs=1.0f/sqrtf(tot*(1.0f/128.0f)+EPS);
          #pragma unroll
          for(int rq=0;rq<4;++rq){ const f32x4 w4=*(const LAS f32x4*)(dnl+8*rq);
            const unsigned lo=cvtpk(ao[i2][4*rq]*rs*w4[0],ao[i2][4*rq+1]*rs*w4[1]), hi_=cvtpk(ao[i2][4*rq+2]*rs*w4[2],ao[i2][4*rq+3]*rs*w4[3]);
            *(LAS u32x2v*)(stg+pos*STG_LD+(8*rq+4*hi)*2)=(u32x2v){lo,hi_}; }
        }
        #pragma unroll
        for(int it=0;it<4;++it){
          const u32x4 v=*(const LAS u32x4*)(stg+(16*it+rrow)*STG_LD+rch*16); const u32x4 z=zn[it]; u32x4 w;
          #pragma unroll
          for(int e=0;e<4;++e) w[e]=cvtpk(bflo(v[e])*bflo(z[e]),bfhi(v[e])*bfhi(z[e]));
          *(u32x4*)(yp+(size_t)((n-1)*CH+16*it)*DM)=w;
        }
      }
      if(n==128)break;
      if(((n+1)&15)==0&&n+1<128)scan_wait_batch(rdy,bh,n+1);
      const LAS unsigned char*rb=ldsb+(n&1)*REC_U+lane*16;
      const float gl=gl_next; gl_next=__hip_atomic_load(GLB+bh*128+((n+1)&127),__ATOMIC_RELAXED,__HIP_MEMORY_SCOPE_AGENT);
      f32x16 av[2];
      #pragma unroll
      for(int i2=0;i2<2;++i2)
        #pragma unroll
        for(int rh=0;rh<2;++rh){ const u32x4 u=un[i2*2+rh];
          #pragma unroll
          for(int q=0;q<4;++q){ av[i2][8*rh+2*q]=bflo(u[q]); av[i2][8*rh+2*q+1]=bfhi(u[q]); } }
      { const unsigned char*upn=up+(size_t)((n+1)&127)*REC_BYTES;
        #pragma unroll
        for(int q=0;q<4;++q){ un[q]=*(const u32x4*)(upn+q*1024); zn[q]=*(const u32x4*)(zdp+(size_t)(n*CH+16*q)*AW); } }
      ao[0]=f32x16{}; ao[1]=f32x16{};
      #define FR(off) (*(const LAS bf16x8*)(rb+(off)))
      #define LDA(B,ks) do{ B[0]=FR(REC_NW+(ks)*1024); B[1]=FR(REC_QD+(ks)*1024); B[2]=FR(REC_NW+(8+(ks))*1024); B[3]=FR(REC_QD+(8+(ks))*1024); }while(0)
      #define MMA(B,ks) do{ const bf16x8 sb_=pack8(S[(ks)>>1],(ks)&1); av[0]=DN_MFMA32(B[0],sb_,av[0]); ao[0]=DN_MFMA32(sb_,B[1],ao[0]); av[1]=DN_MFMA32(B[2],sb_,av[1]); ao[1]=DN_MFMA32(sb_,B[3],ao[1]); }while(0)
      #define SB0() __builtin_amdgcn_sched_barrier(0)
      bf16x8 fa[4],fb[4];
      LDA(fa,0); SB0();
      LDA(fb,1); SB0(); MMA(fa,0); SB0();
      LDA(fa,2); SB0(); MMA(fb,1); SB0();
      LDA(fb,3); SB0(); MMA(fa,2); SB0();
      LDA(fa,4); SB0(); MMA(fb,3); SB0();
      LDA(fb,5); SB0(); MMA(fa,4); SB0();
      LDA(fa,6); SB0(); MMA(fb,5); SB0();
      LDA(fb,7); SB0(); MMA(fa,6); SB0();
      fa[0]=FR(REC_AI+0*1024); fa[1]=FR(REC_AI+1*1024); fa[2]=FR(REC_AI+4*1024); fa[3]=FR(REC_AI+5*1024); SB0();
      MMA(fb,7); SB0();
      #pragma unroll
      for(int t=0;t<4;++t)S[t]=S[t]*gl;
      bf16x8 vb[2][2];
      #pragma unroll
      for(int i2=0;i2<2;++i2){ vb[i2][0]=pack8(av[i2],0); vb[i2][1]=pack8(av[i2],1); }
      SB0();
      fb[0]=FR(REC_AI+6*1024); fb[1]=FR(REC_AI+7*1024); fb[2]=FR(REC_KT+0*1024); fb[3]=FR(REC_KT+1*1024); SB0();
      ao[0]=DN_MFMA32(vb[0][0],fa[0],ao[0]); ao[0]=DN_MFMA32(vb[0][1],fa[1],ao[0]); ao[1]=DN_MFMA32(vb[0][0],fa[2],ao[1]); ao[1]=DN_MFMA32(vb[0][1],fa[3],ao[1]); SB0();
      fa[0]=FR(REC_KT+2*1024); fa[1]=FR(REC_KT+3*1024); fa[2]=FR(REC_KT+4*1024); fa[3]=FR(REC_KT+5*1024); SB0();
      ao[1]=DN_MFMA32(vb[1][0],fb[0],ao[1]); ao[1]=DN_MFMA32(vb[1][1],fb[1],ao[1]); S[0]=DN_MFMA32(fb[2],vb[0][0],S[0]); S[0]=DN_MFMA32(fb[3],vb[0][1],S[0]); SB0();
      fb[0]=FR(REC_KT+6*1024); fb[1]=FR(REC_KT+7*1024); fb[2]=FR(REC_KT+8*1024); fb[3]=FR(REC_KT+9*1024); SB0();
      S[0]=DN_MFMA32(fa[0],vb[1][0],S[0]); S[0]=DN_MFMA32(fa[1],vb[1][1],S[0]); S[1]=DN_MFMA32(fa[2],vb[0][0],S[1]); S[1]=DN_MFMA32(fa[3],vb[0][1],S[1]); SB0();
      fa[0]=FR(REC_KT+10*1024); fa[1]=FR(REC_KT+11*1024); fa[2]=FR(REC_KT+12*1024); fa[3]=FR(REC_KT+13*1024); SB0();
      S[1]=DN_MFMA32(fb[0],vb[1][0],S[1]); S[1]=DN_MFMA32(fb[1],vb[1][1],S[1]); S[2]=DN_MFMA32(fb[2],vb[0][0],S[2]); S[2]=DN_MFMA32(fb[3],vb[0][1],S[2]); SB0();
      fb[0]=FR(REC_KT+14*1024); fb[1]=FR(REC_KT+15*1024); SB0();
      S[2]=DN_MFMA32(fa[0],vb[1][0],S[2]); S[2]=DN_MFMA32(fa[1],vb[1][1],S[2]); S[3]=DN_MFMA32(fa[2],vb[0][0],S[3]); S[3]=DN_MFMA32(fa[3],vb[0][1],S[3]); SB0();
      S[3]=DN_MFMA32(fb[0],vb[1][0],S[3]); S[3]=DN_MFMA32(fb[1],vb[1][1],S[3]); SB0();
      #undef FR
      #undef LDA
      #undef MMA
      #undef SB0
      #pragma unroll
      for(int i2=0;i2<2;++i2){ float p=0.f;
        #pragma unroll
        for(int r=0;r<16;++r)p+=ao[i2][r]*ao[i2][r];
        p+=__shfl_xor(p,32);
        if(hi==0)ssq[(n&1)*256+c4*64+32*i2+r32]=p; }
      asm volatile("s_waitcnt lgkmcnt(0)\n\ts_barrier":::"memory");
    }
  }
  DN_BAR();
}
#undef DN_MFMA32
#undef DN_MFMA4
#undef DN_BAR
}

namespace moba {
using bf16=unsigned short;
using s16x4=__attribute__((ext_vector_type(4)))short;
using f32x16=__attribute__((ext_vector_type(16)))float;
constexpr int D=64,NW=8,QBLK=32,QB=QBLK*NW,KVBLK=64,PITCH=64;
__device__ __forceinline__ int crow(int r,int hi){return (r&3)+8*(r>>2)+4*hi;}
#define SBAR() __builtin_amdgcn_sched_barrier(0)
constexpr int NSLOT=3, SLOTB=8192;
constexpr int NKT=4, LDS_K=0, LDS_V=NKT*SLOTB, LDS_WS=2*NKT*SLOTB, WSW=1024, LDS_OST=LDS_WS+NW*WSW, LDS_TB=LDS_OST+NW*4096, LDS_UNIT=LDS_TB+512, LDS_PFX=LDS_UNIT+64, LDS_BYTES=LDS_PFX+8*132*4;
struct AB { int dbg; const bf16*QA; const bf16*KA; const bf16*VA; const float*KMEAN; const float*rel_bias; const bf16*ZA; bf16*Y; unsigned*SEL; unsigned short*LIST; unsigned*CNT; bf16*OP; float*LP; unsigned*qctl; };
constexpr int LISTCAP=8192, PREVCAP=256;
constexpr float NEGBIG=-1.0e30f;
__device__ __forceinline__ void glds16(const void*gsrc,unsigned lds_dst){unsigned keep;
  asm volatile("s_mov_b32 %0, m0\n\ts_mov_b32 m0, %2\n\ts_nop 0\n\tglobal_load_lds_dwordx4 %1, off\n\ts_mov_b32 m0, %0":"=&s"(keep):"v"(gsrc),"s"(lds_dst):"memory");}
typedef float f32x2_t __attribute__((ext_vector_type(2))); typedef __bf16 bf16x2_t __attribute__((ext_vector_type(2)));
__device__ __forceinline__ unsigned cvtpk_s(float lo,float hi){f32x2_t v={lo,hi};bf16x2_t b=__builtin_convertvector(v,bf16x2_t);return __builtin_bit_cast(unsigned,b);}
#define WAIT_BAR(N) asm volatile("s_waitcnt vmcnt(" #N ") lgkmcnt(0)\n\ts_barrier":::"memory")
__device__ __forceinline__ void qkt(f32x16&p0,f32x16&p1,const char*Kslot,const bf16x8*qr,int r32,int hi){
  const f32x16 negm=f32x16{};
  const char*kb=Kslot+hi*1024+r32*16;
  #pragma unroll
  for(int d0=0;d0<4;++d0){
    const bf16x8 b0=*reinterpret_cast<const bf16x8*>(kb+d0*2048);
    const bf16x8 b1=*reinterpret_cast<const bf16x8*>(kb+d0*2048+512);
    if(d0==0){p0=__builtin_amdgcn_mfma_f32_32x32x16_bf16(b0,qr[0],negm,0,0,0);p1=__builtin_amdgcn_mfma_f32_32x32x16_bf16(b1,qr[0],negm,0,0,0);}
    else{p0=__builtin_amdgcn_mfma_f32_32x32x16_bf16(b0,qr[d0],p0,0,0,0);p1=__builtin_amdgcn_mfma_f32_32x32x16_bf16(b1,qr[d0],p1,0,0,0);}}
}
typedef __attribute__((address_space(3))) const char* lds_cptr;
typedef short v4i16_t __attribute__((ext_vector_type(4)));
__device__ __forceinline__ void kload8(bf16x8*kf,lds_cptr kp){
  kf[0]=*(const __attribute__((address_space(3))) bf16x8*)(kp);      kf[1]=*(const __attribute__((address_space(3))) bf16x8*)(kp+512);
  kf[2]=*(const __attribute__((address_space(3))) bf16x8*)(kp+2048); kf[3]=*(const __attribute__((address_space(3))) bf16x8*)(kp+2560);
  kf[4]=*(const __attribute__((address_space(3))) bf16x8*)(kp+4096); kf[5]=*(const __attribute__((address_space(3))) bf16x8*)(kp+4608);
  kf[6]=*(const __attribute__((address_space(3))) bf16x8*)(kp+6144); kf[7]=*(const __attribute__((address_space(3))) bf16x8*)(kp+6656);
}
__device__ __forceinline__ void kload2(bf16x8*kf,lds_cptr kp,int j){ kf[2*j]=*(const __attribute__((address_space(3))) bf16x8*)(kp+j*2048); kf[2*j+1]=*(const __attribute__((address_space(3))) bf16x8*)(kp+j*2048+512); }
__device__ __forceinline__ s16x4 vtr(lds_cptr p){ return __builtin_bit_cast(s16x4,__builtin_amdgcn_ds_read_tr16_b64_v4i16((__attribute__((address_space(3))) v4i16_t*)p)); }
__device__ __forceinline__ void pv(f32x16*o,int vb,bf16x8 pa0,bf16x8 pa1,bf16x8 pa2,bf16x8 pa3){
  #pragma unroll
  for(int d0=0;d0<2;++d0){s16x4 lo[4],hi[4];
    #pragma unroll
    for(int ks=0;ks<4;++ks){
      asm volatile("ds_read_b64_tr_b16 %0,%1 offset:%c2":"=&v"(lo[ks]):"v"(vb),"i"(d0*4096+ks*1024):"memory");
      asm volatile("ds_read_b64_tr_b16 %0,%1 offset:%c2":"=&v"(hi[ks]):"v"(vb),"i"(d0*4096+ks*1024+512):"memory");}
    asm volatile("s_waitcnt lgkmcnt(0)":::"memory");SBAR();
    #define PK(k) (bf16x8){lo[k][0],lo[k][1],lo[k][2],lo[k][3],hi[k][0],hi[k][1],hi[k][2],hi[k][3]}
    o[d0]=__builtin_amdgcn_mfma_f32_32x32x16_bf16(pa0,PK(0),o[d0],0,0,0);
    o[d0]=__builtin_amdgcn_mfma_f32_32x32x16_bf16(pa1,PK(1),o[d0],0,0,0);
    o[d0]=__builtin_amdgcn_mfma_f32_32x32x16_bf16(pa2,PK(2),o[d0],0,0,0);
    o[d0]=__builtin_amdgcn_mfma_f32_32x32x16_bf16(pa3,PK(3),o[d0],0,0,0);
    #undef PK
  }
}
__device__ __forceinline__ void bandfix(f32x16&p0,f32x16&p1,int t,int qpos,int hi,const float*tb){
  const int kb=64*t+4*hi;
  #pragma unroll
  for(int r=0;r<16;++r){ const int kv=kb+(r&3)+8*(r>>2); const int d0=qpos-kv, d1=d0-32;
    const float b0=tb[d0<0?0:(d0>127?127:d0)], b1=tb[d1<0?0:(d1>127?127:d1)];
    p0[r]=d0<0?NEGBIG:p0[r]+b0; p1[r]=d1<0?NEGBIG:p1[r]+b1; if((r&3)==3)SBAR(); }
}


__device__ __forceinline__ unsigned gate_select(const float*KMEAN,int bh,int qb,const bf16x8*qr,int r32,int hi){
  f32x16 gt=f32x16{};
  const float*km=KMEAN+((size_t)bh*32+r32)*64+hi*8;
  #pragma unroll
  for(int d0=0;d0<4;++d0){ const f32x4 ka=*(const f32x4*)(km+d0*16), kb_=*(const f32x4*)(km+d0*16+4);
    u32x4 w; w.x=cvtpk_s(ka[0],ka[1]); w.y=cvtpk_s(ka[2],ka[3]); w.z=cvtpk_s(kb_[0],kb_[1]); w.w=cvtpk_s(kb_[2],kb_[3]);
    gt=__builtin_amdgcn_mfma_f32_32x32x16_bf16(__builtin_bit_cast(bf16x8,w),qr[d0],gt,0,0,0); }
  float a1=-INFINITY,a2=-INFINITY,a3=-INFINITY;
  const int qbh=qb-4*hi;
  #pragma unroll
  for(int r=0;r<16;++r){ float x=gt[r]; if(crow(r,0)>=qbh)x=-INFINITY; gt[r]=x;
    const float t_=fminf(a1,x); a1=fmaxf(a1,x); const float u_=fminf(a2,t_); a2=fmaxf(a2,t_); a3=fmaxf(a3,u_); }
  const float b1=__shfl_xor(a1,32),b2=__shfl_xor(a2,32),b3=__shfl_xor(a3,32);
  const float th=fmaxf(fmaxf(a3,b3),fmaxf(fminf(a2,b1),fminf(a1,b2)));
  unsigned m_=0u;
  #pragma unroll
  for(int r=0;r<16;++r){ if(gt[r]>=th&&gt[r]>-INFINITY)m_|=1u<<crow(r,0); }
  m_<<=4*hi;
  return m_|(unsigned)__shfl_xor((int)m_,32);
}
__device__ __forceinline__ void route_item(int bh,int qb,const AB&A){
  const int tid=threadIdx.x; int lane=tid&63; asm volatile("":"+v"(lane));
  const int r32=lane&31,hi=lane>>5; const int wid=__builtin_amdgcn_readfirstlane(tid>>6);
  const int s=qb*QB+wid*QBLK+r32;
  const bf16*Qw=A.QA+((size_t)bh*SEQ+s)*PITCH;
  bf16x8 qr[4];
  #pragma unroll
  for(int d0=0;d0<4;++d0)qr[d0]=*reinterpret_cast<const bf16x8*>(&Qw[d0*16+hi*8]);
  const unsigned selmask=gate_select(A.KMEAN,bh,qb,qr,r32,hi);
  if(hi==0)__hip_atomic_store(A.SEL+(size_t)bh*SEQ+s,selmask,__ATOMIC_RELAXED,__HIP_MEMORY_SCOPE_AGENT);
  const unsigned rb=(qb>=1&&hi==0)?(selmask&((1u<<qb)-1u)):0u;
  if(qb>=1){
    unsigned mymask=0u;
    for(int j=0;j<qb;++j){ const unsigned bal=(unsigned)__ballot((rb>>j)&1u); if(lane==j)mymask=bal; }
    unsigned base=0u;
    if(mymask)base=__hip_atomic_fetch_add(A.CNT+((lane==qb-1)?1024:0)+bh*32+lane,(unsigned)__popc(mymask),__ATOMIC_RELAXED,__HIP_MEMORY_SCOPE_AGENT);
    unsigned rbt=rb;
    #pragma unroll
    for(int k=0;k<3;++k){
      const int jj=rbt?(__ffs((int)rbt)-1):0; const bool act=rbt!=0u; rbt&=rbt-1u;
      const unsigned mj=(unsigned)__shfl((int)mymask,jj), bj=(unsigned)__shfl((int)base,jj);
      if(act){ const unsigned pos=bj+(unsigned)__popc(mj&((1u<<r32)-1u)); const bool prev=(jj==qb-1);
        if(pos<(unsigned)(prev?PREVCAP:LISTCAP-PREVCAP)){ unsigned short*dst_=A.LIST+((size_t)bh*32+jj)*LISTCAP+(prev?LISTCAP-PREVCAP:0)+pos; const unsigned val_=(unsigned)(s|(k<<13));
          asm volatile("global_store_short %0, %1, off sc1"::"v"(dst_),"v"(val_):"memory"); } }
    }
  }
}
template<int KIND> __device__ __forceinline__ void attn_group(int bh,int j,unsigned gi,unsigned cnt,const unsigned short*list,const AB&A,char*shm){
  const int tid=threadIdx.x; int lane=tid&63; asm volatile("":"+v"(lane));
  const int r32=lane&31,hi=lane>>5; const int wid=__builtin_amdgcn_readfirstlane(tid>>6);
  const int b=bh>>3,h=bh&7;
  const unsigned lds0=(unsigned)(uintptr_t)shm;
  const float*tb=(const float*)(shm+LDS_TB);
  unsigned entry=0u; int srow;
  if(KIND<2){ const unsigned idx=32u*gi+r32; entry=list[idx<cnt?idx:0u]; srow=(int)(entry&8191u); }
  else srow=256*j+32*(int)gi+r32;
  const bf16*Qw=A.QA+((size_t)bh*SEQ+srow)*PITCH;
  const int vb0=(int)(lds0+LDS_V)+((lane>>4)&1)*32+(lane&3)*8+(4*hi+((lane&15)>>2))*64;
  const char*Kbase=shm+LDS_K; bf16x8 kf[8];
  const lds_cptr shm3=(lds_cptr)shm; const lds_cptr kp0=shm3+LDS_K+hi*1024+r32*16; const lds_cptr vp0=shm3+LDS_V+((lane>>4)&1)*32+(lane&3)*8+(4*hi+((lane&15)>>2))*64;
  constexpr int NT=4;
  bf16x8 qr[4];
  #pragma unroll
  for(int d0=0;d0<4;++d0)qr[d0]=*reinterpret_cast<const bf16x8*>(&Qw[d0*16+hi*8]);
  float l_reg=0.f;f32x16 o[2];o[0]=f32x16{};o[1]=f32x16{};
  const int qpos=srow;
  #define BANDFIX(P0,P1,t) do{ if(KIND==2||(KIND==1&&(t)>=2)){ bandfix(P0,P1,4*j+(t),qpos,hi,tb); } }while(0)
  f32x16 pA0,pA1,pB0,pB1;
  qkt(pA0,pA1,Kbase,qr,r32,hi);asm volatile("s_nop 15\n\ts_nop 7":"+v"(pA0),"+v"(pA1));BANDFIX(pA0,pA1,0);
  _Pragma("unroll") for(int r=0;r<16;++r)pA0[r]=__builtin_amdgcn_exp2f(pA0[r]);
  _Pragma("unroll") for(int r=0;r<16;++r)pA1[r]=__builtin_amdgcn_exp2f(pA1[r]);
  kload8(kf,kp0+SLOTB);
  s16x4 vlo[8],vhi[8]; u32x4 pw0,pw1,pw2,pw3;
  #define PKW(P,B) cvtpk_s(P[B],P[B+1])
  #define PAF(k) __builtin_bit_cast(bf16x8,pw##k)
  #define VFR(i) (bf16x8){vlo[i][0],vlo[i][1],vlo[i][2],vlo[i][3],vhi[i][0],vhi[i][1],vhi[i][2],vhi[i][3]}
  #define PIN(x) asm volatile("":"+v"(x))
  #define GAPA(MF,A0,A1,A2,A3,W0,W1,PW) do{ MF; sacc+=A0; sacc+=A1; sacc+=A2; sacc+=A3; PIN(sacc); W0; W1; PIN(PW); SBAR(); }while(0)
  #define EX(v) __builtin_amdgcn_exp2f(v)
  #define GAPB(MF,X,B) do{ MF; X[B]=EX(X[B]); X[B+1]=EX(X[B+1]); X[B+2]=EX(X[B+2]); X[B+3]=EX(X[B+3]); PIN(X); SBAR(); }while(0)
  #define VRD(i) do{ vlo[i]=vtr(vp_+(((i)>>2)*4096+((i)&3)*1024)); vhi[i]=vtr(vp_+(((i)>>2)*4096+((i)&3)*1024+512)); }while(0)
  #define KRD(G,jj) do{ if(G){ kload2(kf,kp0+((t_)+1)*SLOTB,jj); SBAR(); } }while(0)
  #define STEP(C0,C1,P0,P1,t,GL) do{ SBAR(); constexpr int t_=(t); \
    const lds_cptr vp_=vp0+(t_-1)*SLOTB; const f32x16 zc_=f32x16{}; \
    VRD(0); SBAR(); float sacc=(P0[0]+P0[1]); \
    GAPA(C0=__builtin_amdgcn_mfma_f32_32x32x16_bf16(kf[0],qr[0],zc_,0,0,0), P0[2],P0[3],P0[4],P0[5],     pw0[0]=PKW(P0,0), pw0[1]=PKW(P0,2), pw0); \
    VRD(4); SBAR(); GAPA(C1=__builtin_amdgcn_mfma_f32_32x32x16_bf16(kf[1],qr[0],zc_,0,0,0), P0[6],P0[7],P0[8],P0[9],     pw0[2]=PKW(P0,4), pw0[3]=PKW(P0,6), pw0); \
    VRD(1); SBAR(); GAPA(C0=__builtin_amdgcn_mfma_f32_32x32x16_bf16(kf[2],qr[1],C0,0,0,0),   P0[10],P0[11],P0[12],P0[13], pw1[0]=PKW(P0,8), pw1[1]=PKW(P0,10), pw1); \
    VRD(5); SBAR(); GAPA(C1=__builtin_amdgcn_mfma_f32_32x32x16_bf16(kf[3],qr[1],C1,0,0,0),   P0[14],P0[15],P1[0],P1[1],   pw1[2]=PKW(P0,12),pw1[3]=PKW(P0,14), pw1); \
    VRD(2); SBAR(); GAPA(C0=__builtin_amdgcn_mfma_f32_32x32x16_bf16(kf[4],qr[2],C0,0,0,0),   P1[2],P1[3],P1[4],P1[5],     pw2[0]=PKW(P1,0), pw2[1]=PKW(P1,2), pw2); \
    VRD(6); SBAR(); GAPA(C1=__builtin_amdgcn_mfma_f32_32x32x16_bf16(kf[5],qr[2],C1,0,0,0),   P1[6],P1[7],P1[8],P1[9],     pw2[2]=PKW(P1,4), pw2[3]=PKW(P1,6), pw2); \
    VRD(3); SBAR(); GAPA(C0=__builtin_amdgcn_mfma_f32_32x32x16_bf16(kf[6],qr[3],C0,0,0,0),   P1[10],P1[11],P1[12],P1[13], pw3[0]=PKW(P1,8), pw3[1]=PKW(P1,10), pw3); \
    VRD(7); SBAR(); GAPA(C1=__builtin_amdgcn_mfma_f32_32x32x16_bf16(kf[7],qr[3],C1,0,0,0),   P1[14],P1[15],0.f,0.f,       pw3[2]=PKW(P1,12),pw3[3]=PKW(P1,14), pw3); \
    l_reg+=sacc; \
    BANDFIX(C0,C1,t_); \
    SBAR(); \
    GAPB(o[0]=__builtin_amdgcn_mfma_f32_32x32x16_bf16(PAF(0),VFR(0),o[0],0,0,0), C0,0); \
    GAPB(o[1]=__builtin_amdgcn_mfma_f32_32x32x16_bf16(PAF(0),VFR(4),o[1],0,0,0), C0,4); \
    KRD(GL,0); GAPB(o[0]=__builtin_amdgcn_mfma_f32_32x32x16_bf16(PAF(1),VFR(1),o[0],0,0,0), C0,8); \
    KRD(GL,1); GAPB(o[1]=__builtin_amdgcn_mfma_f32_32x32x16_bf16(PAF(1),VFR(5),o[1],0,0,0), C0,12); \
    KRD(GL,2); GAPB(o[0]=__builtin_amdgcn_mfma_f32_32x32x16_bf16(PAF(2),VFR(2),o[0],0,0,0), C1,0); \
    KRD(GL,3); GAPB(o[1]=__builtin_amdgcn_mfma_f32_32x32x16_bf16(PAF(2),VFR(6),o[1],0,0,0), C1,4); \
    GAPB(o[0]=__builtin_amdgcn_mfma_f32_32x32x16_bf16(PAF(3),VFR(3),o[0],0,0,0), C1,8); \
    GAPB(o[1]=__builtin_amdgcn_mfma_f32_32x32x16_bf16(PAF(3),VFR(7),o[1],0,0,0), C1,12); \
    }while(0)
  STEP(pB0,pB1,pA0,pA1,1,true);
  STEP(pA0,pA1,pB0,pB1,2,true);
  STEP(pB0,pB1,pA0,pA1,3,false);
  { float sacc=pB0[0]+pB0[1]; _Pragma("unroll") for(int r=2;r<16;++r)sacc+=pB0[r]; _Pragma("unroll") for(int r=0;r<16;++r)sacc+=pB1[r]; l_reg+=sacc;
    pw0=(u32x4){PKW(pB0,0),PKW(pB0,2),PKW(pB0,4),PKW(pB0,6)};pw1=(u32x4){PKW(pB0,8),PKW(pB0,10),PKW(pB0,12),PKW(pB0,14)};pw2=(u32x4){PKW(pB1,0),PKW(pB1,2),PKW(pB1,4),PKW(pB1,6)};pw3=(u32x4){PKW(pB1,8),PKW(pB1,10),PKW(pB1,12),PKW(pB1,14)};
    SBAR(); pv(o,vb0+(NT-1)*SLOTB,PAF(0),PAF(1),PAF(2),PAF(3)); }
  #undef PKW
  #undef PAF
  #undef VFR
  #undef PIN
  #undef GAPA
  #undef GAPB
  #undef EX
  #undef VRD
  #undef KRD
  #undef STEP
  #undef BANDFIX
  l_reg+=__shfl_xor(l_reg,32);
  int lane2=threadIdx.x&63; asm volatile("":"+v"(lane2));
  const int r32e=lane2&31,hie=lane2>>5;
  float*wsr=(float*)(shm+LDS_WS)+wid*(WSW/4);
  if(KIND<2){
    if(hie==0){ wsr[r32e*8]=__builtin_amdgcn_rcpf(l_reg); wsr[r32e*8+1]=l_reg; ((unsigned*)wsr)[r32e*8+2]=entry; }
  } else {
    if(hie==0){
      const unsigned selmask=A.SEL[(size_t)bh*SEQ+srow];
      const unsigned rbits=(j>=1)?(selmask&((1u<<j)-1u)):0u; const int nr=__popc(rbits);
      const float*lp=A.LP+((size_t)bh*SEQ+srow)*3; float lk[3]; float lt=l_reg;
      #pragma unroll
      for(int k=0;k<3;++k){ const float t_=lp[k]; lk[k]=(k<nr)?t_:0.f; lt+=lk[k]; }
      const float inv=1.0f/lt;
      wsr[r32e*8]=inv; wsr[r32e*8+1]=lk[0]*inv; wsr[r32e*8+2]=lk[1]*inv; wsr[r32e*8+3]=lk[2]*inv; ((int*)wsr)[r32e*8+4]=nr;
    }
  }
  asm volatile("s_waitcnt lgkmcnt(0)":::"memory");
  float rli[16];
  #pragma unroll
  for(int r=0;r<16;++r)rli[r]=wsr[(crow(r,0)+4*hie)*8];
  { bf16*stg=(bf16*)(shm+LDS_OST)+wid*2048;
    bf16*stgw=stg+(4*hie)*64+r32e;
    #pragma unroll
    for(int r=0;r<16;++r){
      #pragma unroll
      for(int d0=0;d0<2;++d0)stgw[crow(r,0)*64+d0*32]=f2bf(o[d0][r]*rli[r]);}
    asm volatile("s_waitcnt lgkmcnt(0)":::"memory");
    #pragma unroll
    for(int i=0;i<4;++i){const int row=i*8+(lane2>>3),ch=lane2&7; const u32x4 v=*(const u32x4*)(stg+row*64+ch*8);
      if(KIND<2){
        const unsigned e_=((const unsigned*)wsr)[row*8+2]; const unsigned idx=32u*gi+row;
        if(idx<cnt){ const size_t slot=((size_t)bh*SEQ+(e_&8191u))*3+(e_>>13);
          bf16*dst=A.OP+slot*64+ch*8;
          asm volatile("global_store_dwordx4 %0, %1, off sc1\n\ts_nop 1"::"v"(dst),"v"(v):"memory");
          if(ch==0)__hip_atomic_store(A.LP+slot,wsr[row*8+1],__ATOMIC_RELAXED,__HIP_MEMORY_SCOPE_AGENT); }
      } else {
        const size_t rowg=(size_t)bh*SEQ+256*j+32*gi+row; const size_t tok=(size_t)b*SEQ+256*j+32*gi+row; const int nr=((const int*)wsr)[row*8+4];
        float a8[8];
        #pragma unroll
        for(int e=0;e<4;++e){ a8[2*e]=__uint_as_float(v[e]<<16); a8[2*e+1]=__uint_as_float(v[e]&0xffff0000u); }
        const bf16*op=A.OP+(rowg*3)*64+ch*8;
        u32x4 pk[3];
        #pragma unroll
        for(int k=0;k<3;++k) pk[k]=*(const u32x4*)(op+k*64);
        #pragma unroll
        for(int k=0;k<3;++k){ const float f=wsr[row*8+1+k]; const u32x4 p=(k<nr)?pk[k]:(u32x4){0u,0u,0u,0u};
          #pragma unroll
          for(int e=0;e<4;++e){ a8[2*e]+=f*__uint_as_float(p[e]<<16); a8[2*e+1]+=f*__uint_as_float(p[e]&0xffff0000u); } }
        const u32x4 z=*(const u32x4*)(A.ZA+tok*512+h*64+ch*8); u32x4 w;
        #pragma unroll
        for(int e=0;e<4;++e) w[e]=cvtpk_s(a8[2*e]*__uint_as_float(z[e]<<16),a8[2*e+1]*__uint_as_float(z[e]&0xffff0000u));
        *(u32x4*)(A.Y+tok*1024+h*64+ch*8)=w;
      } } }
  asm volatile("s_waitcnt lgkmcnt(0)":::"memory");
}
template<bool OWN> __device__ __forceinline__ void kv_unit(int bh,int j,const AB&A,char*shm){
  const int tid=threadIdx.x; int lane=tid&63; asm volatile("":"+v"(lane));
  const int wid=__builtin_amdgcn_readfirstlane(tid>>6); const int h=bh&7;
  const unsigned lds0=(unsigned)(uintptr_t)shm;
  const bf16*Kh=A.KA+((size_t)bh*SEQ+(size_t)j*256)*PITCH,*Vh=A.VA+((size_t)bh*SEQ+(size_t)j*256)*PITCH;
  const bf16*ksrc=Kh+(long)lane*PITCH+wid*8;
  const bf16*vsrc=Vh+(long)(16*(wid&3)+(lane>>2))*PITCH+(wid>>2)*32+(lane&3)*8;
  const unsigned kdst=lds0+LDS_K+wid*1024, vdst=lds0+LDS_V+wid*1024;
  #pragma unroll
  for(int t=0;t<NKT;++t){ glds16(ksrc+(long)t*KVBLK*PITCH,(unsigned)__builtin_amdgcn_readfirstlane(kdst+t*SLOTB)); glds16(vsrc+(long)t*KVBLK*PITCH,(unsigned)__builtin_amdgcn_readfirstlane(vdst+t*SLOTB)); }
  float*tb=(float*)(shm+LDS_TB);
  if(tid<128) tb[tid]=(A.rel_bias[t5_bucket_dev(tid)*8+h]-A.rel_bias[31*8+h])*1.4426950408889634f;
  asm volatile("s_waitcnt vmcnt(0) lgkmcnt(0)\n\ts_barrier":::"memory");
  if((A.dbg&1)||(OWN&&(A.dbg&2))||(!OWN&&(A.dbg&4))){}
  else if(OWN){ attn_group<2>(bh,j,(unsigned)wid,256u,nullptr,A,shm); }
  else {
    const unsigned short*lst=A.LIST+((size_t)bh*32+j)*LISTCAP;
    const unsigned cf=A.CNT[bh*32+j], cp=A.CNT[1024+bh*32+j];
    const unsigned nf=cf<(unsigned)(LISTCAP-PREVCAP)?cf:(unsigned)(LISTCAP-PREVCAP), np=cp<(unsigned)PREVCAP?cp:(unsigned)PREVCAP;
    const unsigned gp=(np+31u)>>5, gf=(nf+31u)>>5;
    for(unsigned gi=wid;gi<gp+gf;gi+=NW){
      if(gi<gp) attn_group<1>(bh,j,gi,np,lst+(LISTCAP-PREVCAP),A,shm);
      else attn_group<0>(bh,j,gi-gp,nf,lst,A,shm);
    }
  }
  asm volatile("s_waitcnt vmcnt(0) lgkmcnt(0)\n\ts_barrier":::"memory");
  if(!OWN&&threadIdx.x==0)__hip_atomic_fetch_add(A.qctl+512+64*(bh&7),1u,__ATOMIC_RELAXED,__HIP_MEMORY_SCOPE_AGENT);
}
__device__ __forceinline__ void moba_phase(char*lds,const AB&A){
  const int tid=threadIdx.x; volatile unsigned*uw=(volatile unsigned*)(lds+LDS_UNIT);
  const unsigned x0=xb_xcc_id()&7u; unsigned acquired=0u;
  for(unsigned qi=0;qi<8u;){
    const unsigned x=(x0+qi)&7u;
    if(tid==0){ const unsigned k=__hip_atomic_fetch_add(A.qctl+64*x,1u,__ATOMIC_RELAXED,__HIP_MEMORY_SCOPE_AGENT); uw[0]=k; }
    asm volatile("s_waitcnt vmcnt(0) lgkmcnt(0)\n\ts_barrier":::"memory");
    const unsigned k=uw[0];
    asm volatile("s_waitcnt lgkmcnt(0)\n\ts_barrier":::"memory");
    constexpr unsigned T=124u;
    if(k<T){ kv_unit<false>((int)x+8*(int)(k&3u),(int)(k>>2),A,lds); }
    else {
      const unsigned ko=k-T;
      if(ko>=128u){ ++qi; continue; }
      if(!((acquired>>x)&1u)){
        if(tid<64){ unsigned sp=0u; while(__builtin_amdgcn_readfirstlane(__hip_atomic_load(A.qctl+512+64*x,__ATOMIC_RELAXED,__HIP_MEMORY_SCOPE_AGENT))<T){ __builtin_amdgcn_s_sleep(2); if(++sp>(1u<<19))break; }
          __builtin_amdgcn_fence(__ATOMIC_ACQUIRE,"agent"); asm volatile("s_waitcnt vmcnt(0)":::"memory"); }
        asm volatile("s_waitcnt lgkmcnt(0)\n\ts_barrier":::"memory");
        acquired|=1u<<x; }
      kv_unit<true>((int)x+8*(int)(ko&3u),31-(int)(ko>>2),A,lds);
    }
  }
}
#undef SBAR
#undef WAIT_BAR
}
constexpr int CW_AQ = 16384, CW_CNT = 20480, CW_RT = 22592, CW_GQ = 22656, CW_FLAGS = 24576;
__device__ __forceinline__ void p0_phase(const Ptrs& P, LAS unsigned char* lds, int tid, int G) {
    const int lane = tid & 63, wave = tid >> 6;
    LAS float* scr = (LAS float*)lds;
    for (int it = blockIdx.x; it < 1024 + 256; it += G) {
        const bool first = it < 1024; const int r = first ? it : it - 1024; const int kb = r & 15, pb = r >> 4;
        const float* W = first ? P.w_in : P.w_out; const int ldw = first ? NCOL : DM; bf16_t* WT = first ? P.WT1 : P.WT2;
#pragma unroll 4
        for (int i = 0; i < 8; ++i) { const int kk = i * 8 + (tid >> 6), pp = tid & 63, p = pb * 64 + pp; const int c = first ? wt1_logical(p) : p;
            scr[kk * 65 + pp] = W[(size_t)(kb * 64 + kk) * ldw + c]; }
        __syncthreads();
#pragma unroll 4
        for (int i = 0; i < 8; ++i) { const int pp = i * 8 + (tid >> 6), kk = tid & 63;
            WT[(size_t)(pb * 64 + pp) * 1024 + kb * 64 + kk] = f2bf(scr[kk * 65 + pp]); }
        __syncthreads();
    }
    LAS float* w8 = (LAS float*)(lds + 32768);
    for (int i = tid; i < 1024 * 8; i += 512) w8[i] = P.w_in[(size_t)(i >> 3) * NCOL + 4096 + (i & 7)];
    __syncthreads();
    f32x4 nw[4];
#pragma unroll
    for (int j = 0; j < 4; ++j) nw[j] = ((const f32x4*)P.norm_w)[lane + 64 * j];
    const int gw = blockIdx.x * NWAVES + wave, ngw = G * NWAVES;
    for (int row = gw; row < MTOK; row += ngw) {
        const f32x4* xr = (const f32x4*)(P.x + (size_t)row * DM) + lane;
        f32x4 v[4]; float ss = 0.f;
#pragma unroll
        for (int j = 0; j < 4; ++j) { v[j] = xr[64 * j]; ss += v[j][0] * v[j][0] + v[j][1] * v[j][1] + v[j][2] * v[j][2] + v[j][3] * v[j][3]; }
        ss = wave_sum(ss);
        const float rstd = 1.0f / sqrtf(ss * (1.0f / DM) + EPS);
        float d[8];
#pragma unroll
        for (int c = 0; c < 8; ++c) d[c] = 0.f;
#pragma unroll
        for (int j = 0; j < 4; ++j) {
            f32x4 h = v[j] * rstd * nw[j];
            unsigned lo = (unsigned)f2bf(h[0]) | ((unsigned)f2bf(h[1]) << 16), hi = (unsigned)f2bf(h[2]) | ((unsigned)f2bf(h[3]) << 16);
            *(uint2*)(P.HN + (size_t)row * DM + 4 * (lane + 64 * j)) = make_uint2(lo, hi);
#pragma unroll
            for (int e = 0; e < 4; ++e) { const LAS f32x4* wr = (const LAS f32x4*)(w8 + (4 * (lane + 64 * j) + e) * 8); const f32x4 wa = wr[0], wb = wr[1];
#pragma unroll
                for (int c = 0; c < 4; ++c) { d[c] += h[e] * wa[c]; d[4 + c] += h[e] * wb[c]; } }
        }
#pragma unroll
        for (int c = 0; c < 8; ++c) d[c] = wave_sum(d[c]);
        if (lane < 4) {
            const int hh = lane; float bd = d[0], ad = d[4];
            if (hh == 1) { bd = d[1]; ad = d[5]; } else if (hh == 2) { bd = d[2]; ad = d[6]; } else if (hh == 3) { bd = d[3]; ad = d[7]; }
            const float beta = 1.0f / (1.0f + expf(-bd));
            const float z = ad + P.dt_bias[hh];
            const float sp = fmaxf(z, 0.f) + log1pf(expf(-fabsf(z)));
            const float g = -expf(P.a_log[hh]) * sp;
            const int b = row / SEQ, s = row % SEQ;
            P.BETA[(size_t)(b * DH + hh) * SEQ + s] = beta; P.GDEC[(size_t)(b * DH + hh) * SEQ + s] = g;
        }
    }
    __syncthreads();
}

struct Args { const float* in[11]; float* out; unsigned char* ws; int ph_lo, ph_hi, qoff, li; };
__global__ void __launch_bounds__(NWAVES * 64, 2) mega(Args args) {
    extern __shared__ __attribute__((aligned(16))) unsigned char lds_raw[];
    LAS unsigned char* lds = (LAS unsigned char*)lds_raw;
    const int tid = threadIdx.x, G = gridDim.x;
    void* din[11];
#pragma unroll
    for (int i = 0; i < 11; ++i) din[i] = (void*)args.in[i];
    const Ptrs P = make_ptrs(din, args.out, args.ws);
    volatile LAS unsigned* MISC = (volatile LAS unsigned*)(lds + MISC_OFF);
    for (int u = tid; u < (LDS_BYTES - LDSCTL_OFF) / 4; u += NWAVES * 64) ((LAS unsigned*)(lds + LDSCTL_OFF))[u] = 0u;
    __syncthreads();
    XcdBarrier bar = xcd_barrier_post(P.ctl + CW_BAR + args.li * XCD_BAR_WORDS, MISC + 8);
    const int lo = args.ph_lo, hi = args.ph_hi;
#define IN(k) (lo <= (k) && (k) < hi)
#define BOTH(k) (IN(k) && IN((k) + 1))
    if (IN(0)) { p0_phase(P, lds, tid, G); if (BOTH(0)) xcd_barrier(bar); }
    if (IN(1)) {
        pg8::Gemm g{P.HN, P.WT1, MTOK, 4096, DM}; pg8::StaticOrder S; S.init(MTOK, 4096, G, (int)blockIdx.x);
        pg8::EpiProj E{P.QA, P.KA, P.VA, P.ZA, P.ZD, P.QKVD, P.KMEAN, P.qnw, P.knw};
        pg8::gemm_phase<pg8::EpiProj, pg8::StaticOrder, true, true>(lds + RING_OFF, g, S, E);
        if (BOTH(1)) xcd_barrier(bar);
    }
    if (IN(2)) {
        const int dq = args.qoff;
        const moba::AB A{(dq >> 4) & 7, P.QA, P.KA, P.VA, P.KMEAN, P.rel_bias, P.ZA, P.Y, P.SEL, P.LIST, P.ctl + CW_CNT, P.OPART, P.LP, P.ctl + CW_AQ + (dq & ~255)};
        if (blockIdx.x < 16) {
            if (!(dq & 1)) dn::scan_head((int)blockIdx.x, P.REC, P.GLB, P.dnw, P.ZD, (dq & 12) ? (bf16_t*)P.out : P.Y, P.ctl + CW_FLAGS, (char*)lds_raw, dq & 12);
        } else if (!(dq & 128)) {
            volatile LAS unsigned* qw = MISC + 16;
            for (;;) {
                if (tid == 0) { const unsigned k = __hip_atomic_fetch_add(P.ctl + CW_GQ, 1u, __ATOMIC_RELAXED, __HIP_MEMORY_SCOPE_AGENT); qw[0] = k; }
                CBAR_ALL();
                const unsigned k = (unsigned)__builtin_amdgcn_readfirstlane((int)qw[0]);
                CBAR_LDS();
                if (k >= 3072u) break;
                if (k < 1024u) {
                    moba::route_item((int)(k >> 5), (int)(k & 31u), A);
                    CBAR_ALL();
                    if (tid == 0) __hip_atomic_fetch_add(P.ctl + CW_RT, 1u, __ATOMIC_RELAXED, __HIP_MEMORY_SCOPE_AGENT);
                    CBAR_LDS();
                } else {
                    const unsigned cq = k - 1024u; const int c = (int)(cq & 15u) * 128 + (int)(cq >> 4);
                    dn::prep_chunk(c, P.QKVD, P.conv_w, P.BETA, P.GDEC, P.REC + (size_t)c * dn::REC_BYTES, P.GLB, P.ctl + CW_FLAGS, lds);
                }
            }
        }
        if (!(dq & 2)) {
            if (tid < 64) { unsigned sp = 0u;
                while (__builtin_amdgcn_readfirstlane(__hip_atomic_load(P.ctl + CW_RT, __ATOMIC_RELAXED, __HIP_MEMORY_SCOPE_AGENT)) < 1024u) { __builtin_amdgcn_s_sleep(8); if (++sp > (1u << 17)) break; }
                __builtin_amdgcn_fence(__ATOMIC_ACQUIRE, "agent"); asm volatile("s_waitcnt vmcnt(0)" ::: "memory"); }
            CBAR_LDS();
            moba::moba_phase((char*)lds_raw, A);
        }
        if (IN(5)) xcd_barrier(bar);
    }
    if (IN(5)) {
        pg8::Gemm g{P.Y, P.WT2, MTOK, DM, DM}; pg8::StaticOrder S; S.init(MTOK, DM, G, (int)blockIdx.x);
        pg8::EpiOut E{P.x, P.out};
        pg8::gemm_phase<pg8::EpiOut, pg8::StaticOrder, true, true>(lds + RING_OFF, g, S, E);
    }
#undef IN
#undef BOTH
}

extern "C" void kernel_launch(void* const* d_in, const int* in_sizes, int n_in, void* d_out, int out_size, void* d_ws, size_t ws_size, hipStream_t stream) {
    static int grid = 0;
    if (grid == 0) {
        if (n_in != 11 || ws_size < WS_END) { fprintf(stderr, "kernel_launch: unexpected inputs / workspace (%d, %zu)\n", n_in, ws_size); grid = -1; return; }
        int dev = 0, cus = 0;
        if (hipGetDevice(&dev) != hipSuccess || hipDeviceGetAttribute(&cus, hipDeviceAttributeMultiprocessorCount, dev) != hipSuccess) { grid = -1; return; }
        if (hipFuncSetAttribute((const void*)mega, hipFuncAttributeMaxDynamicSharedMemorySize, LDS_BYTES) != hipSuccess) { fprintf(stderr, "kernel_launch: hipFuncSetAttribute failed\n"); grid = -1; return; }
        grid = cus;
    }
    if (grid < 0) return;
    unsigned char* ws = (unsigned char*)d_ws;
    const Ptrs P = make_ptrs(d_in, d_out, ws);
    (void)hipMemsetAsync(ws + WS_CTL, 0, CTL_BYTES, stream);
    Args a{};
    for (int i = 0; i < 11; ++i) a.in[i] = (const float*)d_in[i];
    a.out = (float*)d_out; a.ws = ws;
#ifndef DUPF
#define DUPF 0
#endif
#ifndef DUPP
    a.ph_lo = 0; a.ph_hi = 6;
    hipLaunchKernelGGL(mega, dim3(grid), dim3(NWAVES * 64), LDS_BYTES, stream, a);
#else
    a.ph_lo = 0; a.ph_hi = DUPP + 1;
    hipLaunchKernelGGL(mega, dim3(grid), dim3(NWAVES * 64), LDS_BYTES, stream, a);
    a.ph_lo = DUPP; a.ph_hi = DUPP + 1; a.qoff = 1024 + 128 + DUPF; a.li = 1;
    hipLaunchKernelGGL(mega, dim3(grid), dim3(NWAVES * 64), LDS_BYTES, stream, a);
    if (DUPP < 5) { a.ph_lo = DUPP + 1; a.ph_hi = 6; a.qoff = 0; a.li = 2;
    hipLaunchKernelGGL(mega, dim3(grid), dim3(NWAVES * 64), LDS_BYTES, stream, a); }
#endif
}
```

Before: 912.9 us.

## Split input GEMM to overlap DeltaNet prep/scan with attention projection; offload gated norm to spare waves

The input projection GEMM is split into two halves via a permuted tile order. The DeltaNet-related columns are computed first, so the 16 scan blocks and the chunk-prep workers can start while the remaining blocks compute the attention q/k/v/z columns. MoBA routing is then gated on a new completion counter. The scan's gated RMSNorm and output store move from the MFMA waves to two dedicated waves through a double-buffered staging area. In prep_chunk, a barrier is dropped, the decay scan is done by every wave, and the Q/K decay writes are redistributed across 7 waves. Ready flags are published lazily on the next queue fetch. This adds cross-block sync complexity and reduces the number of GEMM blocks available for the second half.

```diff
diff --git a/kernel.hip b/kernel.hip
--- a/kernel.hip
+++ b/kernel.hip
@@ -40,8 +40,9 @@
     return v;
 }
 __device__ __forceinline__ float silu_f(float x) { return x / (1.0f + __expf(-x)); }
-__host__ __device__ __forceinline__ int wt1_logical(int p) { const int pn = p >> 8, t = p & 255, bj = t >> 7, wc = (t >> 5) & 3, i = t & 31; return 256 * pn + 64 * wc + 32 * bj + i; }
-__host__ __device__ __forceinline__ int wt1_physical(int c) { const int pn = c >> 8, wc = (c >> 6) & 3, bj = (c >> 5) & 1, i = c & 31; return 256 * pn + 128 * bj + 32 * wc + i; }
+__host__ __device__ __forceinline__ int wt1_ltile(int pt) { return pt < 8 ? pt : (pt < 10 ? pt + 6 : pt - 2); }
+__host__ __device__ __forceinline__ int wt1_logical(int p) { const int pn = wt1_ltile(p >> 8), t = p & 255, bj = t >> 7, wc = (t >> 5) & 3, i = t & 31; return 256 * pn + 64 * wc + 32 * bj + i; }
+__host__ __device__ __forceinline__ int wt1_physical(int c) { const int ln = c >> 8, pn = ln < 8 ? ln : (ln < 14 ? ln + 2 : ln - 6), wc = (c >> 6) & 3, bj = (c >> 5) & 1, i = c & 31; return 256 * pn + 128 * bj + 32 * wc + i; }
 
 __device__ __forceinline__ void wt_tile(const float* W, int ldw, bf16_t* WT, int kb, int pb, bool perm, float* lds, int tid) {
 #pragma unroll 4
@@ -485,9 +486,9 @@
 __device__ __forceinline__ float fast_silu(float x) { return x * __builtin_amdgcn_rcpf(1.0f + __expf(-x)); }
 struct EpiProj {
     static constexpr bool PERM = true, AFTER_DRAIN = false;
-    bf16_t *QA, *KA, *VA, *ZA, *ZD, *QKVD; float* KMEAN; const float *qnw, *knw;
+    bf16_t *QA, *KA, *VA, *ZA, *ZD, *QKVD; float* KMEAN; const float *qnw, *knw; int pt_off;
     __device__ __forceinline__ void operator()(const f32x4 (&acc)[2][2][4][2], const Unit& u, int wr, int wc, int fr, int fq) const {
-        const int pn = u.pn, b = u.pm >> 5, blk = u.pm & 31;
+        const int pn = wt1_ltile(u.pn + pt_off), b = u.pm >> 5, blk = u.pm & 31;
         const int s0 = blk * 256 + wr * 64 + fr;
         const int row0 = u.pm * BM + wr * 64 + fr;
         if (pn < 4) {
@@ -677,6 +678,9 @@
 __device__ __forceinline__ float bflo(unsigned w){return __uint_as_float(w<<16);}
 __device__ __forceinline__ float bfhi(unsigned w){return __uint_as_float(w&0xffff0000u);}
 #define DN_MFMA32(a,b,c) __builtin_amdgcn_mfma_f32_32x32x16_bf16((a),(b),(c),0,0,0)
+#ifndef SCANDBG
+#define SCANDBG 0
+#endif
 #define DN_MFMA4(a,b,c) __builtin_amdgcn_mfma_f32_16x16x4f32((a),(b),(c),0,0,0)
 #define DN_BAR() CBAR_ALL()
 __device__ __forceinline__ void st16_wt(void*p,u32x4 v){ asm volatile("global_store_dwordx4 %0, %1, off sc1\n\ts_nop 1"::"v"(p),"v"(v):"memory"); }
@@ -691,15 +695,15 @@
   const int bh=c>>7,n=c&127,b=bh>>2,h=bh&3,s0=n*CH; const size_t tok0=(size_t)b*SEQ+s0;
   LAS float*GC=(LAS float*)(lds+P_GC); LAS float*EG=(LAS float*)(lds+P_EG); LAS float*EKD=(LAS float*)(lds+P_EKD); LAS float*BT=(LAS float*)(lds+P_BETA);
   LAS float*XT=(LAS float*)(lds+P_XT); LAS float*LF=(LAS float*)(lds+P_LF); LAS float*DF=(LAS float*)(lds+P_DF);
+  float g_l=GDEC[(size_t)bh*SEQ+s0+lane]; const float bt_l=BETA[(size_t)bh*SEQ+s0+lane];
+  #pragma unroll
+  for(int o=1;o<64;o<<=1){ const float t=__shfl_up(g_l,o); if(lane>=o)g_l+=t; }
+  const float eg_l=__expf(g_l);
   if(wid==0){
-    float g=GDEC[(size_t)bh*SEQ+s0+lane];
-    #pragma unroll
-    for(int o=1;o<64;o<<=1){ const float t=__shfl_up(g,o); if(lane>=o)g+=t; }
-    const float gl=__shfl(g,63);
-    GC[lane]=g; EG[lane]=__expf(g); EKD[lane]=__expf(gl-g); BT[lane]=BETA[(size_t)bh*SEQ+s0+lane];
-    if(lane==63)__hip_atomic_store(GLB+c,__expf(g),__ATOMIC_RELAXED,__HIP_MEMORY_SCOPE_AGENT);
+    const float gl=__shfl(g_l,63);
+    GC[lane]=g_l; EG[lane]=eg_l; EKD[lane]=__expf(gl-g_l); BT[lane]=bt_l;
+    if(lane==63)__hip_atomic_store(GLB+c,eg_l,__ATOMIC_RELAXED,__HIP_MEMORY_SCOPE_AGENT);
   }
-  DN_BAR();
   {
     float cw[3][4][2];
     #pragma unroll
@@ -726,12 +730,12 @@
       const int ch=2*lane; const int off=((ch>>3)*64+pos)*16+(ch&7)*2;
       *(LAS unsigned*)(lds+P_QI+off)=cvtpk(q0,q1);
       *(LAS unsigned*)(lds+P_KI+off)=cvtpk(k0,k1);
-      const float bt=BT[pos], be=bt*EG[pos];
+      const float bt=__shfl(bt_l,pos), be=bt*__shfl(eg_l,pos);
       XT[(ch)*XT_LD+pos]=v[2][0]*bt; XT[(ch+1)*XT_LD+pos]=v[2][1]*bt;
       XT[(128+ch)*XT_LD+pos]=k0*be; XT[(128+ch+1)*XT_LD+pos]=k1*be;
     }
   }
-  DN_BAR();
+  CBAR_LDS();
   {
     const int r32=lane&31,hi=lane>>5;
     if(wid<6){
@@ -756,25 +760,9 @@
         for(int s=0;s<2;++s){ u32x4 w; w.x=cvtpk(o_[8*s],o_[8*s+1]); w.y=cvtpk(o_[8*s+2],o_[8*s+3]); w.z=cvtpk(o_[8*s+4],o_[8*s+5]); w.w=cvtpk(o_[8*s+6],o_[8*s+7]);
           st16_wt(rec+REC_AI+((tb*4+2*ta+s)*64+lane)*16,w); }
       }
-    } else {
-      if(wid==6){
-        #pragma unroll 4
-        for(int f=0;f<16;++f){ const int i2=f>>3,ks=f&7,pos=32*i2+r32; const float e=EG[pos];
-          const u32x2v lo=*(const LAS u32x2v*)(lds+P_QI+((2*ks)*64+pos)*16+8*hi), hi2=*(const LAS u32x2v*)(lds+P_QI+((2*ks+1)*64+pos)*16+8*hi);
-          u32x4 w; w.x=cvtpk(bflo(lo.x)*e,bfhi(lo.x)*e); w.y=cvtpk(bflo(lo.y)*e,bfhi(lo.y)*e); w.z=cvtpk(bflo(hi2.x)*e,bfhi(hi2.x)*e); w.w=cvtpk(bflo(hi2.y)*e,bfhi(hi2.y)*e);
-          st16_wt(rec+REC_QD+(f*64+lane)*16,w); }
-      } else {
-        #pragma unroll 2
-        for(int f=0;f<16;++f){ const int t=f>>2,ks=f&3,dk=32*t+r32; const LAS unsigned short*kp=(const LAS unsigned short*)(lds+P_KI+(dk>>3)*1024+(dk&7)*2);
-          float x[8];
-          #pragma unroll
-          for(int j=0;j<8;++j){ const int pos=16*ks+8*(j>>2)+4*hi+(j&3); x[j]=__uint_as_float(((unsigned)kp[pos*8])<<16)*EKD[pos]; }
-          u32x4 w; w.x=cvtpk(x[0],x[1]); w.y=cvtpk(x[2],x[3]); w.z=cvtpk(x[4],x[5]); w.w=cvtpk(x[6],x[7]);
-          st16_wt(rec+REC_KT+(f*64+lane)*16,w); }
-      }
     }
   }
-  DN_BAR();
+  CBAR_LDS();
   if(wid==0){
     const int bb=lane>>4,j=lane&15; float t[16];
     #pragma unroll
@@ -782,8 +770,26 @@
       #pragma unroll
       for(int m=0;m<i;++m) s-=LF[(16*bb+i)*LF_LD+16*bb+m]*t[m];
       t[i]=s; DF[(bb*16+i)*DF_LD+j]=s; }
+  } else {
+    const int r32=lane&31,hi=lane>>5;
+    for(int f=wid-1;f<32;f+=7){
+      if(f<16){
+        const int i2=f>>3,ks=f&7,pos=32*i2+r32; const float e=EG[pos];
+        const u32x2v lo=*(const LAS u32x2v*)(lds+P_QI+((2*ks)*64+pos)*16+8*hi), hi2=*(const LAS u32x2v*)(lds+P_QI+((2*ks+1)*64+pos)*16+8*hi);
+        u32x4 w; w.x=cvtpk(bflo(lo.x)*e,bfhi(lo.x)*e); w.y=cvtpk(bflo(lo.y)*e,bfhi(lo.y)*e); w.z=cvtpk(bflo(hi2.x)*e,bfhi(hi2.x)*e); w.w=cvtpk(bflo(hi2.y)*e,bfhi(hi2.y)*e);
+        st16_wt(rec+REC_QD+(f*64+lane)*16,w);
+      } else {
+        const int f2=f-16,t=f2>>2,ks=f2&3,dk=32*t+r32; const LAS unsigned short*kp=(const LAS unsigned short*)(lds+P_KI+(dk>>3)*1024+(dk&7)*2);
+        const f32x4 e0=*(const LAS f32x4*)(EKD+16*ks+4*hi), e1=*(const LAS f32x4*)(EKD+16*ks+8+4*hi);
+        float x[8];
+        #pragma unroll
+        for(int j=0;j<8;++j){ const int pos=16*ks+8*(j>>2)+4*hi+(j&3); x[j]=__uint_as_float(((unsigned)kp[pos*8])<<16)*((j<4)?e0[j&3]:e1[j&3]); }
+        u32x4 w; w.x=cvtpk(x[0],x[1]); w.y=cvtpk(x[2],x[3]); w.z=cvtpk(x[4],x[5]); w.w=cvtpk(x[6],x[7]);
+        st16_wt(rec+REC_KT+(f2*64+lane)*16,w);
+      }
+    }
   }
-  DN_BAR();
+  CBAR_LDS();
   {
     const int cl=lane&15,g=lane>>4;
     #pragma unroll 1
@@ -820,8 +826,6 @@
       }
     }
   }
-  DN_BAR();
-  if(threadIdx.x==0)__hip_atomic_store(flags+c,1u,__ATOMIC_RELAXED,__HIP_MEMORY_SCOPE_AGENT);
   CBAR_LDS();
 }
 
@@ -840,76 +844,96 @@
   }
   CBAR_LDS();
 }
-constexpr int SC_RING=2*REC_U, SC_STG=SC_RING, STG_LD=80, SC_SSQ=SC_STG+4*64*STG_LD, SC_DNW=SC_SSQ+2*4*64*4, SC_TCH=SC_DNW+512, SC_END=SC_TCH+1024;
+#define DN_M(a,b,c) ((DBG&1)?(c):DN_MFMA32(a,b,c))
+constexpr int SC_RING=2*REC_U, SC_STG=SC_RING, STG_LD=80, STG_BYTES=4*64*STG_LD, SC_SSQ=SC_STG+2*STG_BYTES, SC_TCH=SC_SSQ+2*4*64*4, SC_END=SC_TCH+512;
 static_assert(SC_END<=160*1024-1024,"scan LDS");
-__device__ __forceinline__ void scan_head(int bh,const unsigned char*REC,const float*GLB,const float*dnw,const bf16_t*ZD,bf16_t*Y,const unsigned*rdy,char*shm,int flags){
+template<int DBG> __device__ __forceinline__ void scan_head(int bh,const unsigned char*REC,const float*GLB,const float*dnw,const bf16_t*ZD,bf16_t*Y,const unsigned*rdy,char*shm,int flags){
   const int tid=threadIdx.x; int lane=tid&63; asm volatile("":"+v"(lane));
   const int wid=__builtin_amdgcn_readfirstlane(tid>>6);
   const int b=bh>>2,h=bh&3;
   const unsigned lds0=(unsigned)(uintptr_t)shm;
   const LAS unsigned char*ldsb=(const LAS unsigned char*)shm;
   const unsigned char*recb=REC+(size_t)bh*128*REC_BYTES;
-  if(tid<128)((LAS float*)(ldsb+SC_DNW))[tid]=dnw[tid];
+  const size_t tokb=(size_t)b*SEQ;
   scan_wait_batch(rdy,bh,0);
-  if(wid>=4){
+  if(wid>=4&&wid<6){
     const int lw=wid-4;
     #define DN_FILL(nn,bufoff) do{ const unsigned char*src_=recb+(size_t)(nn)*REC_BYTES+lane*16; \
-      _Pragma("unroll") for(int p=0;p<14;++p) glds16(src_+(lw+4*p)*1024,(unsigned)__builtin_amdgcn_readfirstlane(lds0+(bufoff)+(lw+4*p)*1024)); }while(0)
+      _Pragma("unroll") for(int p=0;p<28;++p) glds16(src_+(lw+2*p)*1024,(unsigned)__builtin_amdgcn_readfirstlane(lds0+(bufoff)+(lw+2*p)*1024)); }while(0)
     if(!(flags&4)){ DN_FILL(0,0); }
     DN_BAR();
-    for(int n=0;n<128;++n){
-      if(((n+1)&15)==0&&n+1<128)scan_wait_batch(rdy,bh,n+1);
-      if(n+1<128&&!(flags&4)){ DN_FILL(n+1,((n+1)&1)*REC_U); }
+    for(int n=0;n<=128;++n){
+      if(n<128){
+        if(((n+1)&15)==0&&n+1<128)scan_wait_batch(rdy,bh,n+1);
+        if(n+1<128&&!(flags&4)){ DN_FILL(n+1,((n+1)&1)*REC_U); }
+      }
       DN_BAR();
     }
     #undef DN_FILL
+  } else if(wid>=6){
+    const int ow=wid-6;
+    const int rrow=lane>>2,rch=lane&3;
+    const bf16_t*zdp=ZD+(tokb+rrow)*AW+h*128+64*ow+8*rch; bf16_t*yp=Y+(tokb+rrow)*DM+512+h*128+64*ow+8*rch;
+    f32x4 wv[2][2];
+    #pragma unroll
+    for(int c=0;c<2;++c){ wv[c][0]=*(const f32x4*)(dnw+64*ow+32*c+8*rch); wv[c][1]=*(const f32x4*)(dnw+64*ow+32*c+8*rch+4); }
+    u32x4 zn[2][4],zq[2][4];
+    #pragma unroll
+    for(int c=0;c<2;++c)
+      #pragma unroll
+      for(int q=0;q<4;++q) zn[c][q]=*(const u32x4*)(zdp+(size_t)(16*q)*AW+32*c);
+    asm volatile("s_waitcnt lgkmcnt(0)\n\ts_barrier":::"memory");
+    for(int n=0;n<=128;++n){
+      if(n<128&&((n+1)&15)==0&&n+1<128)scan_wait_batch(rdy,bh,n+1);
+      if(n>0&&n<128&&!(DBG&2)){
+        #pragma unroll
+        for(int c=0;c<2;++c)
+          #pragma unroll
+          for(int q=0;q<4;++q) zq[c][q]=*(const u32x4*)(zdp+(size_t)(n*CH+16*q)*AW+32*c);
+      }
+      if(n>0&&!(DBG&2)){
+        const LAS float*sq=(const LAS float*)(ldsb+SC_SSQ)+((n-1)&1)*256;
+        #pragma unroll
+        for(int it=0;it<4;++it){
+          const int pos=16*it+rrow;
+          const float tot=(sq[pos]+sq[64+pos])+(sq[128+pos]+sq[192+pos]);
+          const float rs=1.0f/sqrtf(tot*(1.0f/128.0f)+EPS);
+          #pragma unroll
+          for(int c=0;c<2;++c){
+            const LAS unsigned char*stg=ldsb+SC_STG+((n-1)&1)*STG_BYTES+(2*ow+c)*64*STG_LD;
+            const u32x4 v=*(const LAS u32x4*)(stg+pos*STG_LD+rch*16); const u32x4 z=zn[c][it]; const f32x4 w0=wv[c][0],w1=wv[c][1]; u32x4 w;
+            w[0]=cvtpk(bflo(v[0])*rs*w0[0]*bflo(z[0]),bfhi(v[0])*rs*w0[1]*bfhi(z[0])); w[1]=cvtpk(bflo(v[1])*rs*w0[2]*bflo(z[1]),bfhi(v[1])*rs*w0[3]*bfhi(z[1]));
+            w[2]=cvtpk(bflo(v[2])*rs*w1[0]*bflo(z[2]),bfhi(v[2])*rs*w1[1]*bfhi(z[2])); w[3]=cvtpk(bflo(v[3])*rs*w1[2]*bflo(z[3]),bfhi(v[3])*rs*w1[3]*bfhi(z[3]));
+            *(u32x4*)(yp+(size_t)((n-1)*CH+16*it)*DM+32*c)=w;
+          }
+        }
+        #pragma unroll
+        for(int c=0;c<2;++c)
+          #pragma unroll
+          for(int q=0;q<4;++q) zn[c][q]=zq[c][q];
+      }
+      asm volatile("s_waitcnt lgkmcnt(0)\n\ts_barrier":::"memory");
+    }
   } else if(flags&8){
     asm volatile("s_waitcnt lgkmcnt(0)\n\ts_barrier":::"memory");
     for(int n=0;n<128;++n){ if(((n+1)&15)==0&&n+1<128)scan_wait_batch(rdy,bh,n+1); asm volatile("s_waitcnt lgkmcnt(0)\n\ts_barrier":::"memory"); }
+    asm volatile("s_waitcnt lgkmcnt(0)\n\ts_barrier":::"memory");
   } else {
     const int c4=wid,r32=lane&31,hi=lane>>5;
     f32x16 S[4];
     #pragma unroll
     for(int t=0;t<4;++t)S[t]=f32x16{};
-    f32x16 ao[2]; ao[0]=f32x16{}; ao[1]=f32x16{};
-    LAS unsigned char*stg=(LAS unsigned char*)(ldsb+SC_STG)+c4*64*STG_LD;
-    LAS float*ssq=(LAS float*)(ldsb+SC_SSQ);
-    const LAS float*dnl=(const LAS float*)(ldsb+SC_DNW)+32*c4+4*hi;
-    const size_t tokb=(size_t)b*SEQ;
-    const int rrow=lane>>2,rch=lane&3;
-    const bf16_t*zdp=ZD+(tokb+rrow)*AW+h*128+32*c4+8*rch; bf16_t*yp=Y+(tokb+rrow)*DM+512+h*128+32*c4+8*rch;
     const unsigned char*up=recb+REC_U+(size_t)(c4*4)*1024+lane*16;
-    u32x4 un[4],zn[4];
+    u32x4 un[4];
     #pragma unroll
-    for(int q=0;q<4;++q){ un[q]=*(const u32x4*)(up+q*1024); zn[q]=*(const u32x4*)(zdp+(size_t)(16*q)*AW); }
+    for(int q=0;q<4;++q) un[q]=*(const u32x4*)(up+q*1024);
     float gl_next=__hip_atomic_load(GLB+bh*128,__ATOMIC_RELAXED,__HIP_MEMORY_SCOPE_AGENT);
     asm volatile("s_waitcnt lgkmcnt(0)\n\ts_barrier":::"memory");
-    for(int n=0;n<=128;++n){
-      if(n>0){
-        const LAS float*sq=ssq+((n-1)&1)*256;
-        #pragma unroll
-        for(int i2=0;i2<2;++i2){
-          const int pos=32*i2+r32;
-          const float tot=(sq[pos]+sq[64+pos])+(sq[128+pos]+sq[192+pos]);
-          const float rs=1.0f/sqrtf(tot*(1.0f/128.0f)+EPS);
-          #pragma unroll
-          for(int rq=0;rq<4;++rq){ const f32x4 w4=*(const LAS f32x4*)(dnl+8*rq);
-            const unsigned lo=cvtpk(ao[i2][4*rq]*rs*w4[0],ao[i2][4*rq+1]*rs*w4[1]), hi_=cvtpk(ao[i2][4*rq+2]*rs*w4[2],ao[i2][4*rq+3]*rs*w4[3]);
-            *(LAS u32x2v*)(stg+pos*STG_LD+(8*rq+4*hi)*2)=(u32x2v){lo,hi_}; }
-        }
-        #pragma unroll
-        for(int it=0;it<4;++it){
-          const u32x4 v=*(const LAS u32x4*)(stg+(16*it+rrow)*STG_LD+rch*16); const u32x4 z=zn[it]; u32x4 w;
-          #pragma unroll
-          for(int e=0;e<4;++e) w[e]=cvtpk(bflo(v[e])*bflo(z[e]),bfhi(v[e])*bfhi(z[e]));
-          *(u32x4*)(yp+(size_t)((n-1)*CH+16*it)*DM)=w;
-        }
-      }
-      if(n==128)break;
+    for(int n=0;n<128;++n){
       if(((n+1)&15)==0&&n+1<128)scan_wait_batch(rdy,bh,n+1);
       const LAS unsigned char*rb=ldsb+(n&1)*REC_U+lane*16;
       const float gl=gl_next; gl_next=__hip_atomic_load(GLB+bh*128+((n+1)&127),__ATOMIC_RELAXED,__HIP_MEMORY_SCOPE_AGENT);
-      f32x16 av[2];
+      f32x16 av[2],ao[2];
       #pragma unroll
       for(int i2=0;i2<2;++i2)
         #pragma unroll
@@ -918,54 +942,62 @@
           for(int q=0;q<4;++q){ av[i2][8*rh+2*q]=bflo(u[q]); av[i2][8*rh+2*q+1]=bfhi(u[q]); } }
       { const unsigned char*upn=up+(size_t)((n+1)&127)*REC_BYTES;
         #pragma unroll
-        for(int q=0;q<4;++q){ un[q]=*(const u32x4*)(upn+q*1024); zn[q]=*(const u32x4*)(zdp+(size_t)(n*CH+16*q)*AW); } }
+        for(int q=0;q<4;++q) un[q]=*(const u32x4*)(upn+q*1024); }
       ao[0]=f32x16{}; ao[1]=f32x16{};
       #define FR(off) (*(const LAS bf16x8*)(rb+(off)))
-      #define LDA(B,ks) do{ B[0]=FR(REC_NW+(ks)*1024); B[1]=FR(REC_QD+(ks)*1024); B[2]=FR(REC_NW+(8+(ks))*1024); B[3]=FR(REC_QD+(8+(ks))*1024); }while(0)
-      #define MMA(B,ks) do{ const bf16x8 sb_=pack8(S[(ks)>>1],(ks)&1); av[0]=DN_MFMA32(B[0],sb_,av[0]); ao[0]=DN_MFMA32(sb_,B[1],ao[0]); av[1]=DN_MFMA32(B[2],sb_,av[1]); ao[1]=DN_MFMA32(sb_,B[3],ao[1]); }while(0)
       #define SB0() __builtin_amdgcn_sched_barrier(0)
-      bf16x8 fa[4],fb[4];
-      LDA(fa,0); SB0();
-      LDA(fb,1); SB0(); MMA(fa,0); SB0();
-      LDA(fa,2); SB0(); MMA(fb,1); SB0();
-      LDA(fb,3); SB0(); MMA(fa,2); SB0();
-      LDA(fa,4); SB0(); MMA(fb,3); SB0();
-      LDA(fb,5); SB0(); MMA(fa,4); SB0();
-      LDA(fa,6); SB0(); MMA(fb,5); SB0();
-      LDA(fb,7); SB0(); MMA(fa,6); SB0();
-      fa[0]=FR(REC_AI+0*1024); fa[1]=FR(REC_AI+1*1024); fa[2]=FR(REC_AI+4*1024); fa[3]=FR(REC_AI+5*1024); SB0();
-      MMA(fb,7); SB0();
+      bf16x8 fa[4],fb[4],Sb[8];
+      #pragma unroll
+      for(int ks=0;ks<8;++ks)Sb[ks]=pack8(S[ks>>1],ks&1);
+      #define LDN(B,k0) do{ B[0]=FR(REC_NW+(k0)*1024); B[1]=FR(REC_NW+(8+(k0))*1024); B[2]=FR(REC_NW+((k0)+1)*1024); B[3]=FR(REC_NW+(9+(k0))*1024); }while(0)
+      #define MMN(B,k0) do{ av[0]=DN_M(B[0],Sb[k0],av[0]); av[1]=DN_M(B[1],Sb[k0],av[1]); av[0]=DN_M(B[2],Sb[(k0)+1],av[0]); av[1]=DN_M(B[3],Sb[(k0)+1],av[1]); }while(0)
+      #define LDQ(B,k0) do{ B[0]=FR(REC_QD+(k0)*1024); B[1]=FR(REC_QD+(8+(k0))*1024); B[2]=FR(REC_QD+((k0)+1)*1024); B[3]=FR(REC_QD+(9+(k0))*1024); }while(0)
+      #define MMQ(B,k0) do{ ao[0]=DN_M(Sb[k0],B[0],ao[0]); ao[1]=DN_M(Sb[k0],B[1],ao[1]); ao[0]=DN_M(Sb[(k0)+1],B[2],ao[0]); ao[1]=DN_M(Sb[(k0)+1],B[3],ao[1]); }while(0)
+      LDN(fa,0); SB0();
+      LDN(fb,2); SB0(); MMN(fa,0); SB0();
+      LDN(fa,4); SB0(); MMN(fb,2); SB0();
+      LDN(fb,6); SB0(); MMN(fa,4); SB0();
+      LDQ(fa,0); SB0(); MMN(fb,6); SB0();
+      LDQ(fb,2); SB0(); MMQ(fa,0); SB0();
       #pragma unroll
       for(int t=0;t<4;++t)S[t]=S[t]*gl;
+      LDQ(fa,4); SB0(); MMQ(fb,2); SB0();
       bf16x8 vb[2][2];
       #pragma unroll
       for(int i2=0;i2<2;++i2){ vb[i2][0]=pack8(av[i2],0); vb[i2][1]=pack8(av[i2],1); }
-      SB0();
-      fb[0]=FR(REC_AI+6*1024); fb[1]=FR(REC_AI+7*1024); fb[2]=FR(REC_KT+0*1024); fb[3]=FR(REC_KT+1*1024); SB0();
-      ao[0]=DN_MFMA32(vb[0][0],fa[0],ao[0]); ao[0]=DN_MFMA32(vb[0][1],fa[1],ao[0]); ao[1]=DN_MFMA32(vb[0][0],fa[2],ao[1]); ao[1]=DN_MFMA32(vb[0][1],fa[3],ao[1]); SB0();
-      fa[0]=FR(REC_KT+2*1024); fa[1]=FR(REC_KT+3*1024); fa[2]=FR(REC_KT+4*1024); fa[3]=FR(REC_KT+5*1024); SB0();
-      ao[1]=DN_MFMA32(vb[1][0],fb[0],ao[1]); ao[1]=DN_MFMA32(vb[1][1],fb[1],ao[1]); S[0]=DN_MFMA32(fb[2],vb[0][0],S[0]); S[0]=DN_MFMA32(fb[3],vb[0][1],S[0]); SB0();
-      fb[0]=FR(REC_KT+6*1024); fb[1]=FR(REC_KT+7*1024); fb[2]=FR(REC_KT+8*1024); fb[3]=FR(REC_KT+9*1024); SB0();
-      S[0]=DN_MFMA32(fa[0],vb[1][0],S[0]); S[0]=DN_MFMA32(fa[1],vb[1][1],S[0]); S[1]=DN_MFMA32(fa[2],vb[0][0],S[1]); S[1]=DN_MFMA32(fa[3],vb[0][1],S[1]); SB0();
-      fa[0]=FR(REC_KT+10*1024); fa[1]=FR(REC_KT+11*1024); fa[2]=FR(REC_KT+12*1024); fa[3]=FR(REC_KT+13*1024); SB0();
-      S[1]=DN_MFMA32(fb[0],vb[1][0],S[1]); S[1]=DN_MFMA32(fb[1],vb[1][1],S[1]); S[2]=DN_MFMA32(fb[2],vb[0][0],S[2]); S[2]=DN_MFMA32(fb[3],vb[0][1],S[2]); SB0();
-      fb[0]=FR(REC_KT+14*1024); fb[1]=FR(REC_KT+15*1024); SB0();
-      S[2]=DN_MFMA32(fa[0],vb[1][0],S[2]); S[2]=DN_MFMA32(fa[1],vb[1][1],S[2]); S[3]=DN_MFMA32(fa[2],vb[0][0],S[3]); S[3]=DN_MFMA32(fa[3],vb[0][1],S[3]); SB0();
-      S[3]=DN_MFMA32(fb[0],vb[1][0],S[3]); S[3]=DN_MFMA32(fb[1],vb[1][1],S[3]); SB0();
+      LDQ(fb,6); SB0(); MMQ(fa,4); SB0();
+      fa[0]=FR(REC_AI+0*1024); fa[1]=FR(REC_AI+1*1024); fa[2]=FR(REC_AI+4*1024); fa[3]=FR(REC_AI+5*1024); SB0();
+      MMQ(fb,6); SB0();
+      fb[0]=FR(REC_KT+0*1024); fb[1]=FR(REC_KT+1*1024); fb[2]=FR(REC_KT+2*1024); fb[3]=FR(REC_KT+3*1024); SB0();
+      ao[0]=DN_M(vb[0][0],fa[0],ao[0]); ao[0]=DN_M(vb[0][1],fa[1],ao[0]); ao[1]=DN_M(vb[0][0],fa[2],ao[1]); ao[1]=DN_M(vb[0][1],fa[3],ao[1]); SB0();
+      fa[0]=FR(REC_KT+4*1024); fa[1]=FR(REC_KT+5*1024); fa[2]=FR(REC_KT+6*1024); fa[3]=FR(REC_KT+7*1024); SB0();
+      S[0]=DN_M(fb[0],vb[0][0],S[0]); S[0]=DN_M(fb[1],vb[0][1],S[0]); S[0]=DN_M(fb[2],vb[1][0],S[0]); S[0]=DN_M(fb[3],vb[1][1],S[0]); SB0();
+      fb[0]=FR(REC_KT+8*1024); fb[1]=FR(REC_KT+9*1024); fb[2]=FR(REC_KT+10*1024); fb[3]=FR(REC_KT+11*1024); SB0();
+      S[1]=DN_M(fa[0],vb[0][0],S[1]); S[1]=DN_M(fa[1],vb[0][1],S[1]); S[1]=DN_M(fa[2],vb[1][0],S[1]); S[1]=DN_M(fa[3],vb[1][1],S[1]); SB0();
+      fa[0]=FR(REC_KT+12*1024); fa[1]=FR(REC_KT+13*1024); fa[2]=FR(REC_KT+14*1024); fa[3]=FR(REC_KT+15*1024); SB0();
+      S[2]=DN_M(fb[0],vb[0][0],S[2]); S[2]=DN_M(fb[1],vb[0][1],S[2]); S[2]=DN_M(fb[2],vb[1][0],S[2]); S[2]=DN_M(fb[3],vb[1][1],S[2]); SB0();
+      fb[0]=FR(REC_AI+6*1024); fb[1]=FR(REC_AI+7*1024); SB0();
+      S[3]=DN_M(fa[0],vb[0][0],S[3]); S[3]=DN_M(fa[1],vb[0][1],S[3]); S[3]=DN_M(fa[2],vb[1][0],S[3]); S[3]=DN_M(fa[3],vb[1][1],S[3]); SB0();
+      ao[1]=DN_M(vb[1][0],fb[0],ao[1]); ao[1]=DN_M(vb[1][1],fb[1],ao[1]); SB0();
       #undef FR
-      #undef LDA
-      #undef MMA
+      #undef LDN
+      #undef MMN
+      #undef LDQ
+      #undef MMQ
       #undef SB0
-      #pragma unroll
-      for(int i2=0;i2<2;++i2){ float p=0.f;
-        #pragma unroll
-        for(int r=0;r<16;++r)p+=ao[i2][r]*ao[i2][r];
-        p+=__shfl_xor(p,32);
-        if(hi==0)ssq[(n&1)*256+c4*64+32*i2+r32]=p; }
+      { LAS unsigned char*stg=(LAS unsigned char*)(ldsb+SC_STG)+(n&1)*STG_BYTES+c4*64*STG_LD; LAS float*ssq=(LAS float*)(ldsb+SC_SSQ)+(n&1)*256+c4*64;
+        #pragma unroll
+        for(int i2=0;i2<2;++i2){ float p=0.f; const int pos=32*i2+r32;
+          #pragma unroll
+          for(int r=0;r<16;++r)p+=ao[i2][r]*ao[i2][r];
+          p+=__shfl_xor(p,32);
+          if(hi==0)ssq[pos]=p;
+          #pragma unroll
+          for(int rq=0;rq<4;++rq) *(LAS u32x2v*)(stg+pos*STG_LD+(8*rq+4*hi)*2)=(u32x2v){cvtpk(ao[i2][4*rq],ao[i2][4*rq+1]),cvtpk(ao[i2][4*rq+2],ao[i2][4*rq+3])}; } }
       asm volatile("s_waitcnt lgkmcnt(0)\n\ts_barrier":::"memory");
     }
+    asm volatile("s_waitcnt lgkmcnt(0)\n\ts_barrier":::"memory");
   }
-  DN_BAR();
 }
 #undef DN_MFMA32
 #undef DN_MFMA4
@@ -1266,7 +1298,7 @@
 #undef SBAR
 #undef WAIT_BAR
 }
-constexpr int CW_AQ = 16384, CW_CNT = 20480, CW_RT = 22592, CW_GQ = 22656, CW_FLAGS = 24576;
+constexpr int CW_AQ = 16384, CW_CNT = 20480, CW_RT = 22592, CW_GQ = 22656, CW_GQ2 = 22720, CW_G1B = 22784, CW_FLAGS = 24576;
 __device__ __forceinline__ void p0_phase(const Ptrs& P, LAS unsigned char* lds, int tid, int G) {
     const int lane = tid & 63, wave = tid >> 6;
     LAS float* scr = (LAS float*)lds;
@@ -1343,33 +1375,65 @@
 #define BOTH(k) (IN(k) && IN((k) + 1))
     if (IN(0)) { p0_phase(P, lds, tid, G); if (BOTH(0)) xcd_barrier(bar); }
     if (IN(1)) {
-        pg8::Gemm g{P.HN, P.WT1, MTOK, 4096, DM}; pg8::StaticOrder S; S.init(MTOK, 4096, G, (int)blockIdx.x);
-        pg8::EpiProj E{P.QA, P.KA, P.VA, P.ZA, P.ZD, P.QKVD, P.KMEAN, P.qnw, P.knw};
+        pg8::Gemm g{P.HN, P.WT1 + (size_t)2048 * DM, MTOK, 2048, DM}; pg8::StaticOrder S; S.init(MTOK, 2048, G, (int)blockIdx.x);
+        pg8::EpiProj E{P.QA, P.KA, P.VA, P.ZA, P.ZD, P.QKVD, P.KMEAN, P.qnw, P.knw, 8};
         pg8::gemm_phase<pg8::EpiProj, pg8::StaticOrder, true, true>(lds + RING_OFF, g, S, E);
         if (BOTH(1)) xcd_barrier(bar);
     }
+#define GEMM1B_AND_PUBLISH() do{ \
+                pg8::Gemm g{P.HN, P.WT1, MTOK, 2048, DM}; pg8::StaticOrder S; S.init(MTOK, 2048, G - 16, (int)blockIdx.x - 16); \
+                pg8::EpiProj E{P.QA, P.KA, P.VA, P.ZA, P.ZD, P.QKVD, P.KMEAN, P.qnw, P.knw, 0}; \
+                pg8::gemm_phase<pg8::EpiProj, pg8::StaticOrder, true, true>(lds + RING_OFF, g, S, E); \
+                CBAR_ALL();                                \
+                if (tid == 0) { __builtin_amdgcn_fence(__ATOMIC_RELEASE, "agent"); asm volatile("s_waitcnt vmcnt(0)" ::: "memory"); \
+                    __hip_atomic_fetch_add(P.ctl + CW_G1B, 1u, __ATOMIC_RELAXED, __HIP_MEMORY_SCOPE_AGENT); } \
+                CBAR_LDS(); }while(0)
     if (IN(2)) {
         const int dq = args.qoff;
         const moba::AB A{(dq >> 4) & 7, P.QA, P.KA, P.VA, P.KMEAN, P.rel_bias, P.ZA, P.Y, P.SEL, P.LIST, P.ctl + CW_CNT, P.OPART, P.LP, P.ctl + CW_AQ + (dq & ~255)};
         if (blockIdx.x < 16) {
-            if (!(dq & 1)) dn::scan_head((int)blockIdx.x, P.REC, P.GLB, P.dnw, P.ZD, (dq & 12) ? (bf16_t*)P.out : P.Y, P.ctl + CW_FLAGS, (char*)lds_raw, dq & 12);
+            if (!(dq & 1)) {
+#ifdef SCANDBG
+                if (dq & 12) dn::scan_head<SCANDBG>((int)blockIdx.x, P.REC, P.GLB, P.dnw, P.ZD, (bf16_t*)P.out, P.ctl + CW_FLAGS, (char*)lds_raw, dq & 12); else
+#endif
+                dn::scan_head<0>((int)blockIdx.x, P.REC, P.GLB, P.dnw, P.ZD, (dq & 12) ? (bf16_t*)P.out : P.Y, P.ctl + CW_FLAGS, (char*)lds_raw, dq & 12); }
         } else if (!(dq & 128)) {
             volatile LAS unsigned* qw = MISC + 16;
+            int pend0 = -1, pend1 = -1;
             for (;;) {
                 if (tid == 0) { const unsigned k = __hip_atomic_fetch_add(P.ctl + CW_GQ, 1u, __ATOMIC_RELAXED, __HIP_MEMORY_SCOPE_AGENT); qw[0] = k; }
                 CBAR_ALL();
+                if (pend0 >= 0) { if (tid == 0) { __hip_atomic_store(P.ctl + CW_FLAGS + pend0, 1u, __ATOMIC_RELAXED, __HIP_MEMORY_SCOPE_AGENT); __hip_atomic_store(P.ctl + CW_FLAGS + pend1, 1u, __ATOMIC_RELAXED, __HIP_MEMORY_SCOPE_AGENT); } pend0 = -1; }
                 const unsigned k = (unsigned)__builtin_amdgcn_readfirstlane((int)qw[0]);
                 CBAR_LDS();
-                if (k >= 3072u) break;
-                if (k < 1024u) {
-                    moba::route_item((int)(k >> 5), (int)(k & 31u), A);
-                    CBAR_ALL();
-                    if (tid == 0) __hip_atomic_fetch_add(P.ctl + CW_RT, 1u, __ATOMIC_RELAXED, __HIP_MEMORY_SCOPE_AGENT);
-                    CBAR_LDS();
-                } else {
-                    const unsigned cq = k - 1024u; const int c = (int)(cq & 15u) * 128 + (int)(cq >> 4);
-                    dn::prep_chunk(c, P.QKVD, P.conv_w, P.BETA, P.GDEC, P.REC + (size_t)c * dn::REC_BYTES, P.GLB, P.ctl + CW_FLAGS, lds);
-                }
+                if (k >= 1024u) break;
+                const unsigned cq = 2u * k;
+                pend0 = (int)(cq & 15u) * 128 + (int)(cq >> 4); pend1 = (int)((cq + 1u) & 15u) * 128 + (int)((cq + 1u) >> 4);
+                dn::prep_chunk(pend0, P.QKVD, P.conv_w, P.BETA, P.GDEC, P.REC + (size_t)pend0 * dn::REC_BYTES, P.GLB, P.ctl + CW_FLAGS, lds);
+                dn::prep_chunk(pend1, P.QKVD, P.conv_w, P.BETA, P.GDEC, P.REC + (size_t)pend1 * dn::REC_BYTES, P.GLB, P.ctl + CW_FLAGS, lds);
+#ifdef PREP2
+                dn::prep_chunk(pend0, P.QKVD, P.conv_w, P.BETA, P.GDEC, P.REC + (size_t)pend0 * dn::REC_BYTES, P.GLB, P.ctl + CW_FLAGS, lds);
+                dn::prep_chunk(pend1, P.QKVD, P.conv_w, P.BETA, P.GDEC, P.REC + (size_t)pend1 * dn::REC_BYTES, P.GLB, P.ctl + CW_FLAGS, lds);
+#endif
+            }
+            GEMM1B_AND_PUBLISH();
+            if (tid < 64) { unsigned sp = 0u;
+                while (__builtin_amdgcn_readfirstlane(__hip_atomic_load(P.ctl + CW_G1B, __ATOMIC_RELAXED, __HIP_MEMORY_SCOPE_AGENT)) < (unsigned)(G - 16)) { __builtin_amdgcn_s_sleep(8); if (++sp > (1u << 17)) break; }
+                __builtin_amdgcn_fence(__ATOMIC_ACQUIRE, "agent"); asm volatile("s_waitcnt vmcnt(0)" ::: "memory"); }
+            CBAR_LDS();
+            for (;;) {
+                if (tid == 0) { const unsigned k = __hip_atomic_fetch_add(P.ctl + CW_GQ2, 1u, __ATOMIC_RELAXED, __HIP_MEMORY_SCOPE_AGENT); qw[0] = k; }
+                CBAR_ALL();
+                const unsigned k = (unsigned)__builtin_amdgcn_readfirstlane((int)qw[0]);
+                CBAR_LDS();
+                if (k >= 1024u) break;
+                moba::route_item((int)(k >> 5), (int)(k & 31u), A);
+#ifdef ROUTE2
+                { moba::AB A2 = A; A2.SEL = (unsigned*)P.LP; A2.LIST = (unsigned short*)P.OPART; A2.CNT = P.ctl + 32768; moba::route_item((int)(k >> 5), (int)(k & 31u), A2); }
+#endif
+                CBAR_ALL();
+                if (tid == 0) __hip_atomic_fetch_add(P.ctl + CW_RT, 1u, __ATOMIC_RELAXED, __HIP_MEMORY_SCOPE_AGENT);
+                CBAR_LDS();
             }
         }
         if (!(dq & 2)) {
@@ -1413,6 +1477,9 @@
     a.ph_lo = 0; a.ph_hi = 6;
     hipLaunchKernelGGL(mega, dim3(grid), dim3(NWAVES * 64), LDS_BYTES, stream, a);
 #else
+#ifdef FIRSTF
+    a.qoff = FIRSTF;
+#endif
     a.ph_lo = 0; a.ph_hi = DUPP + 1;
     hipLaunchKernelGGL(mega, dim3(grid), dim3(NWAVES * 64), LDS_BYTES, stream, a);
     a.ph_lo = DUPP; a.ph_hi = DUPP + 1; a.qoff = 1024 + 128 + DUPF; a.li = 1;
```

Result: faster. 847.9 us (-7.1%).
